# Performance work log

Measured on AMD Instinct MI355X. Metric: run time of the kernel, lower is better.

## Reference

```python
"""Hybrid streaming encoder trunk, one inference step (two request groups, shared weights).

Each of the DEPTH layers applies sandwich RMSNorm around two sub-layers.

Token-mixing sub-layer (parallel branches, Griffin-style gated merge):
  xn = RMSNorm(x); one combined input projection xn @ w_in gives columns for
  (a) differential attention: 8 heads, q1/q2/k1/k2 of width 64 and v of width 128,
      partial rotary (theta 5e5) on the first 16 dims of every 64-dim q/k component,
      block-causal chunk mask (CHUNK=64); weights = softmax1 - lambda * softmax2;
      per-head RMSNorm, times (1 - lambda_init);
  (b) GLA: 4 heads, key dim 128, value dim 256, low-rank (rank 16) forget gate
      log a = logsigmoid(.)/16, per-token causal recurrence S_t = diag(a_t) S_{t-1} + k_t^T v_t
      computed chunk-wise, per-head RMSNorm times swish output gate;
  (c) two D_MODEL-wide sigmoid merge gates.
  merged = sig(g_a) * o_attn + sig(g_b) * o_gla ; h = x + RMSNorm(merged @ w_o).
Channel sub-layer: u, g = RMSNorm(h) @ w_up; g -> causal depthwise conv (width 3);
  out = h + RMSNorm((gelu(conv(g)) * u) @ w_down).

Inputs:
  x_prompt (BATCH, SEQ, D_MODEL)     first frames of new streams, positions 0..SEQ-1
  x_sample (DEC_BATCH, DEC_SEQ, D_MODEL)  next frames, positions PAST_LEN..PAST_LEN+DEC_SEQ-1
  cache_k  (DEPTH, DEC_BATCH, PAST_LEN, DA_HEADS, 2*DA_HEAD_DIM)  rotated [k1|k2] rows
  cache_v  (DEPTH, DEC_BATCH, PAST_LEN, DA_HEADS, DA_V_DIM)
  state_gla  (DEPTH, DEC_BATCH, GLA_HEADS, GLA_DK, GLA_DV)
  state_conv (DEPTH, DEC_BATCH, CONV_W-1, D_FF)   last up-projected gate rows
  weights stacked with a leading DEPTH axis.
Output tuple:
  (y_prompt (BATCH, SEQ, D_MODEL),
   y_sample (DEC_BATCH, DEC_SEQ, D_MODEL),
   k_prompt (DEPTH, BATCH, SEQ, DA_HEADS, 2*DA_HEAD_DIM),
   v_prompt (DEPTH, BATCH, SEQ, DA_HEADS, DA_V_DIM),
   gla_prompt (DEPTH, BATCH, GLA_HEADS, GLA_DK, GLA_DV),
   conv_prompt (DEPTH, BATCH, CONV_W-1, D_FF),
   k_sample (DEPTH, DEC_BATCH, DEC_SEQ, DA_HEADS, 2*DA_HEAD_DIM),
   v_sample (DEPTH, DEC_BATCH, DEC_SEQ, DA_HEADS, DA_V_DIM),
   gla_sample (DEPTH, DEC_BATCH, GLA_HEADS, GLA_DK, GLA_DV),
   conv_sample (DEPTH, DEC_BATCH, CONV_W-1, D_FF))
"""
import math
import jax, jax.numpy as jnp
from jax import lax

D_MODEL = 1024
BATCH = 8
SEQ = 8192
DEPTH = 2
DEC_BATCH = 32
DEC_SEQ = 16
PAST_LEN = 2048

CHUNK = 64
Q_BLOCK = 128
DA_HEADS = 8
DA_HEAD_DIM = 64
DA_K_ROW = 2 * DA_HEAD_DIM
DA_V_DIM = 2 * DA_HEAD_DIM
ROPE_DIM = DA_HEAD_DIM // 4
ROPE_THETA = 500000.0
GLA_HEADS = 4
GLA_DK = D_MODEL // 2 // GLA_HEADS
GLA_DV = D_MODEL // GLA_HEADS
GLA_RANK = 16
GLA_GATE_NORM = 16.0
D_FF = 2816
CONV_W = 3
EPS = 1e-6
DA_QK = DA_HEADS * 2 * DA_HEAD_DIM
DA_V = DA_HEADS * DA_V_DIM
GLA_QK = GLA_HEADS * GLA_DK
GLA_V = GLA_HEADS * GLA_DV
D_IN = 2 * DA_QK + DA_V + 2 * GLA_QK + 2 * GLA_V + GLA_RANK + 2 * D_MODEL


def _rmsnorm(x, w):
    xf = x.astype(jnp.float32)
    y = xf * lax.rsqrt(jnp.mean(xf * xf, axis=-1, keepdims=True) + EPS)
    return (y * w.astype(jnp.float32)).astype(x.dtype)


def _rope(x, pos):
    half = ROPE_DIM // 2
    inv = ROPE_THETA ** (-jnp.arange(half, dtype=jnp.float32) * 2.0 / ROPE_DIM)
    ang = pos.astype(jnp.float32)[:, None] * inv[None, :]
    cos = jnp.cos(ang)[None, :, None, None, :].astype(x.dtype)
    sin = jnp.sin(ang)[None, :, None, None, :].astype(x.dtype)
    x1 = x[..., :half]
    x2 = x[..., half:ROPE_DIM]
    return jnp.concatenate([x1 * cos - x2 * sin, x2 * cos + x1 * sin, x[..., ROPE_DIM:]], axis=-1)


def _diff_weights(s, lam):
    p = jax.nn.softmax(s, axis=-1)
    return p[:, :, 0] - lam * p[:, :, 1]


def _diff_attn_prompt(q, k, v, lam):
    B, S = q.shape[0], q.shape[1]
    nb = S // Q_BLOCK
    qb = jnp.moveaxis(q.reshape(B, nb, Q_BLOCK, DA_HEADS, 2, DA_HEAD_DIM), 1, 0)
    kpos = jnp.arange(S)
    vf = v.astype(jnp.float32)
    scale = DA_HEAD_DIM ** -0.5

    def block(args):
        qi, bi = args
        s = jnp.einsum('bqhcd,bkhcd->bhcqk', qi, k).astype(jnp.float32) * scale
        qpos = bi * Q_BLOCK + jnp.arange(Q_BLOCK)
        limit = (qpos // CHUNK + 1) * CHUNK
        mask = kpos[None, :] < limit[:, None]
        s = jnp.where(mask, s, -jnp.inf)
        w = _diff_weights(s, lam)
        return jnp.einsum('bhqk,bkhd->bqhd', w, vf)

    o = lax.map(block, (qb, jnp.arange(nb)))
    return jnp.moveaxis(o, 0, 1).reshape(B, S, DA_HEADS, DA_V_DIM)


def _diff_attn_sample(q, k_all, v_all, lam):
    s = jnp.einsum('bqhcd,bkhcd->bhcqk', q, k_all).astype(jnp.float32) * (DA_HEAD_DIM ** -0.5)
    w = _diff_weights(s, lam)
    return jnp.einsum('bhqk,bkhd->bqhd', w, v_all.astype(jnp.float32))


def _gla_chunk(S, inp):
    q, k, v, g = inp
    C = q.shape[2]
    b = jnp.cumsum(g, axis=2)
    o_inter = jnp.einsum('bhtk,bhkv->bhtv', q * jnp.exp(b), S)
    causal = jnp.tril(jnp.ones((C, C), dtype=bool))
    rel = b[:, :, :, None, :] - b[:, :, None, :, :]
    decay = jnp.exp(jnp.where(causal[:, :, None], rel, -jnp.inf))
    A = jnp.sum(q[:, :, :, None, :] * k[:, :, None, :, :] * decay, axis=-1)
    o = o_inter + jnp.einsum('bhts,bhsv->bhtv', A, v)
    b_last = b[:, :, -1:, :]
    S_new = (jnp.exp(b_last[:, :, 0, :])[..., None] * S
             + jnp.einsum('bhsk,bhsv->bhkv', k * jnp.exp(b_last - b), v))
    return S_new, o


def _gla(q, k, v, g, S0):
    B, H, L = q.shape[0], q.shape[1], q.shape[2]
    C = CHUNK if L % CHUNK == 0 else L
    n = L // C

    def split(t):
        return jnp.moveaxis(t.reshape(B, H, n, C, t.shape[-1]), 2, 0)

    S, o = lax.scan(_gla_chunk, S0, (split(q), split(k), split(v), split(g)))
    o = jnp.moveaxis(o, 0, 2).reshape(B, H, L, GLA_DV)
    return o, S


def _layer(x, pos, kv_past, S0, conv_past, li, w_in, w_gk2, b_gk2, lq1, lk1, lq2, lk2,
           da_norm_w, gla_norm_w, w_o, pre_mix_w, post_mix_w, pre_ffn_w, post_ffn_w,
           w_up, conv_w, conv_b, w_down):
    B, L = x.shape[0], x.shape[1]
    f32 = jnp.float32
    xn = _rmsnorm(x, pre_mix_w)
    proj = xn @ w_in
    sizes = (DA_QK, DA_QK, DA_V, GLA_QK, GLA_QK, GLA_V, GLA_V, GLA_RANK, D_MODEL)
    cuts = []
    acc = 0
    for sz in sizes:
        acc += sz
        cuts.append(acc)
    qa, ka, va, qg, kg, vg, rg, lr, ga, gb = jnp.split(proj, cuts, axis=-1)

    qa = _rope(qa.reshape(B, L, DA_HEADS, 2, DA_HEAD_DIM), pos)
    ka = _rope(ka.reshape(B, L, DA_HEADS, 2, DA_HEAD_DIM), pos)
    va = va.reshape(B, L, DA_HEADS, DA_V_DIM)
    lam_init = 0.8 - 0.6 * math.exp(-0.3 * li)
    lam = (jnp.exp(jnp.sum(lq1.astype(f32) * lk1.astype(f32)))
           - jnp.exp(jnp.sum(lq2.astype(f32) * lk2.astype(f32))) + lam_init)
    if kv_past is None:
        oa = _diff_attn_prompt(qa, ka, va, lam)
    else:
        k_past, v_past = kv_past
        P = k_past.shape[1]
        k_all = jnp.concatenate(
            [k_past.reshape(B, P, DA_HEADS, 2, DA_HEAD_DIM).astype(ka.dtype), ka], axis=1)
        v_all = jnp.concatenate([v_past.astype(va.dtype), va], axis=1)
        oa = _diff_attn_sample(qa, k_all, v_all, lam)
    oa = (_rmsnorm(oa, da_norm_w) * (1.0 - lam_init)).reshape(B, L, D_MODEL).astype(x.dtype)
    new_k = ka.reshape(B, L, DA_HEADS, DA_K_ROW)
    new_v = va

    def heads(t, d):
        return t.reshape(B, L, GLA_HEADS, d).transpose(0, 2, 1, 3).astype(f32)

    gk = jax.nn.log_sigmoid((lr @ w_gk2 + b_gk2).astype(f32)) / GLA_GATE_NORM
    og, S_new = _gla(heads(qg, GLA_DK) * (GLA_DK ** -0.5), heads(kg, GLA_DK),
                     heads(vg, GLA_DV), heads(gk, GLA_DK), S0.astype(f32))
    og = og.transpose(0, 2, 1, 3)
    og = _rmsnorm(og, gla_norm_w) * jax.nn.silu(rg.astype(f32)).reshape(B, L, GLA_HEADS, GLA_DV)
    ob = og.reshape(B, L, D_MODEL).astype(x.dtype)

    merged = jax.nn.sigmoid(ga) * oa + jax.nn.sigmoid(gb) * ob
    h = x + _rmsnorm(merged @ w_o, post_mix_w)

    hn = _rmsnorm(h, pre_ffn_w)
    u, g = jnp.split(hn @ w_up, [D_FF], axis=-1)
    gpad = jnp.concatenate([conv_past.astype(g.dtype), g], axis=1)
    gc = conv_b + sum(conv_w[j] * gpad[:, j:j + L] for j in range(CONV_W))
    ffn = (jax.nn.gelu(gc, approximate=True) * u) @ w_down
    out = h + _rmsnorm(ffn, post_ffn_w)
    return out, new_k, new_v, S_new, gpad[:, -(CONV_W - 1):]


def setup_inputs(seed: int = 0) -> dict:
    key = jax.random.key(seed)
    ks = jax.random.split(key, 32)
    nrm = jax.random.normal
    f32 = jnp.float32
    return {
        "x_prompt": nrm(ks[0], (BATCH, SEQ, D_MODEL), f32),
        "x_sample": nrm(ks[1], (DEC_BATCH, DEC_SEQ, D_MODEL), f32),
        "cache_k": nrm(ks[2], (DEPTH, DEC_BATCH, PAST_LEN, DA_HEADS, DA_K_ROW), f32),
        "cache_v": nrm(ks[3], (DEPTH, DEC_BATCH, PAST_LEN, DA_HEADS, DA_V_DIM), f32),
        "state_gla": nrm(ks[4], (DEPTH, DEC_BATCH, GLA_HEADS, GLA_DK, GLA_DV), f32),
        "state_conv": nrm(ks[5], (DEPTH, DEC_BATCH, CONV_W - 1, D_FF), f32),
        "w_in": nrm(ks[6], (DEPTH, D_MODEL, D_IN), f32) * D_MODEL ** -0.5,
        "w_gk2": nrm(ks[7], (DEPTH, GLA_RANK, GLA_QK), f32) * GLA_RANK ** -0.5,
        "b_gk2": nrm(ks[8], (DEPTH, GLA_QK), f32) * 0.1,
        "lambda_q1": nrm(ks[9], (DEPTH, DA_HEAD_DIM), f32) * 0.1,
        "lambda_k1": nrm(ks[10], (DEPTH, DA_HEAD_DIM), f32) * 0.1,
        "lambda_q2": nrm(ks[11], (DEPTH, DA_HEAD_DIM), f32) * 0.1,
        "lambda_k2": nrm(ks[12], (DEPTH, DA_HEAD_DIM), f32) * 0.1,
        "da_norm_w": 1.0 + 0.05 * nrm(ks[13], (DEPTH, DA_V_DIM), f32),
        "gla_norm_w": 1.0 + 0.05 * nrm(ks[14], (DEPTH, GLA_DV), f32),
        "w_o": nrm(ks[15], (DEPTH, D_MODEL, D_MODEL), f32) * D_MODEL ** -0.5,
        "pre_mix_w": 1.0 + 0.05 * nrm(ks[16], (DEPTH, D_MODEL), f32),
        "post_mix_w": 1.0 + 0.05 * nrm(ks[17], (DEPTH, D_MODEL), f32),
        "pre_ffn_w": 1.0 + 0.05 * nrm(ks[18], (DEPTH, D_MODEL), f32),
        "post_ffn_w": 1.0 + 0.05 * nrm(ks[19], (DEPTH, D_MODEL), f32),
        "w_up": nrm(ks[20], (DEPTH, D_MODEL, 2 * D_FF), f32) * D_MODEL ** -0.5,
        "conv_w": nrm(ks[21], (DEPTH, CONV_W, D_FF), f32) * CONV_W ** -0.5,
        "conv_b": nrm(ks[22], (DEPTH, D_FF), f32) * 0.02,
        "w_down": nrm(ks[23], (DEPTH, D_FF, D_MODEL), f32) * D_FF ** -0.5,
    }


def reference(x_prompt, x_sample, cache_k, cache_v, state_gla, state_conv,
              w_in, w_gk2, b_gk2, lambda_q1, lambda_k1, lambda_q2, lambda_k2,
              da_norm_w, gla_norm_w, w_o, pre_mix_w, post_mix_w, pre_ffn_w, post_ffn_w,
              w_up, conv_w, conv_b, w_down):
    B, S = x_prompt.shape[0], x_prompt.shape[1]
    L = x_sample.shape[1]
    P = cache_k.shape[2]
    pos_p = jnp.arange(S)
    pos_s = P + jnp.arange(L)
    hp, hs = x_prompt, x_sample
    kp_l, vp_l, sp_l, cp_l = [], [], [], []
    ks_l, vs_l, ss_l, cs_l = [], [], [], []
    for li in range(DEPTH):
        params = (w_in[li], w_gk2[li], b_gk2[li], lambda_q1[li], lambda_k1[li],
                  lambda_q2[li], lambda_k2[li], da_norm_w[li], gla_norm_w[li], w_o[li],
                  pre_mix_w[li], post_mix_w[li], pre_ffn_w[li], post_ffn_w[li],
                  w_up[li], conv_w[li], conv_b[li], w_down[li])
        S0_p = jnp.zeros((B, GLA_HEADS, GLA_DK, GLA_DV), jnp.float32)
        conv0_p = jnp.zeros((B, CONV_W - 1, D_FF), x_prompt.dtype)
        hp, kp, vp, sp, cp = _layer(hp, pos_p, None, S0_p, conv0_p, li, *params)
        hs, kn, vn, sn, cn = _layer(hs, pos_s, (cache_k[li], cache_v[li]),
                                    state_gla[li], state_conv[li], li, *params)
        kp_l.append(kp); vp_l.append(vp); sp_l.append(sp); cp_l.append(cp)
        ks_l.append(kn); vs_l.append(vn); ss_l.append(sn.astype(state_gla.dtype)); cs_l.append(cn)
    return (hp, hs,
            jnp.stack(kp_l), jnp.stack(vp_l), jnp.stack(sp_l), jnp.stack(cp_l),
            jnp.stack(ks_l), jnp.stack(vs_l), jnp.stack(ss_l), jnp.stack(cs_l))
```

## Files before the change

kernel.hip:

```cpp
#include <hip/hip_runtime.h>
#include <cstdio>
#include <cstdint>
#include <cmath>
__device__ __forceinline__ int opaque_tid() { int t = threadIdx.x; asm volatile("" : "+v"(t)); return t; }
namespace pg8 {
#define PG8_LAS __attribute__((address_space(3)))
typedef unsigned short bf16_t;
typedef short bf16x8 __attribute__((ext_vector_type(8)));
typedef float f32x4 __attribute__((ext_vector_type(4)));
typedef unsigned u32x4 __attribute__((ext_vector_type(4)));
constexpr int BM = 256, BK = 64, HALF = 128, HTB = HALF * BK * 2  , STAGE_BYTES = 8 * HTB, NXCD = 8, WGM = 8;

__host__ __device__ __forceinline__ int lds_byte(int r, int c) { const int st = (r >> 4) * 2 + (c >> 5), rr = r & 15, cc = c & 31, ob = rr * 64 + cc * 2; return st * 1024 + (ob ^ (((ob >> 9) & 1) << 5)); }
__host__ __device__ __forceinline__ void stage_rc(int b, int& R, int& C) { const int st = b / 1024, sb = b % 1024, swz = sb ^ (((sb >> 9) & 1) << 5); R = (st >> 1) * 16 + swz / 64; C = (st & 1) * 32 + (swz % 64) / 2; }
__host__ __device__ __forceinline__ int perm32(int rho) { const int n = rho >> 4, i = rho & 15; return 8 * (i >> 2) + 4 * n + (i & 3); }

struct Unit { int pm, pn; };
struct Gemm { const __attribute__((address_space(1))) bf16_t* A; const __attribute__((address_space(1))) bf16_t* Bt; int M, N, K; };

struct StaticOrder {
    int nM, nN, nwg, G, c;
    __host__ __device__ void init(int M, int N, int G_, int c_) { nM = M / BM; nN = N / BM; nwg = nM * nN; G = G_; c = c_; }
    __host__ __device__ bool next(int i, Unit& u) const {
        const long L = (long)i * G + c; if (L >= nwg) return false;
        int wgid = (int)L; { const int q = nwg / NXCD, r = nwg % NXCD, xcd = wgid % NXCD, off = wgid / NXCD; wgid = (xcd < r ? xcd * (q + 1) : r * (q + 1) + (xcd - r) * q) + off; }
        const int nig = WGM * nN, gid = wgid / nig, fm = gid * WGM, gsz = (nM - fm) < WGM ? (nM - fm) : WGM;
        u.pm = fm + ((wgid % nig) % gsz); u.pn = (wgid % nig) / gsz; return true;
    }
    __device__ __forceinline__ void a_ready(const Unit&) const {}
    __device__ __forceinline__ void done(const Unit&) const {}
};

__device__ __forceinline__ unsigned cvt_pk_bf16(float lo, float hi) { unsigned r; asm volatile("v_cvt_pk_bf16_f32 %0, %1, %2" : "=v"(r) : "v"(lo), "v"(hi)); return r; }
template <class Epi, class Sched, bool ALIGN_EPI = false, bool SP2 = false>
__device__ __forceinline__ void gemm_phase(PG8_LAS unsigned char* lds, const Gemm g, const Sched& S, const Epi& E) {
    const int tid = opaque_tid(), wid = __builtin_amdgcn_readfirstlane(tid >> 6), lane = tid & 63, wr = wid >> 2, wc = wid & 3, fr = lane & 15, fq = lane >> 4;
    const int K = g.K, nt = K / BK;
    unsigned voffA[2], voffB[2];
#pragma unroll
    for (int i = 0; i < 2; ++i) { int R, C; stage_rc(tid * 16 + i * 8192, R, C); const int Rb = Epi::PERM ? ((R & ~31) + perm32(R & 31)) : R;
        voffA[i] = (unsigned)(R * K + C) * 2u; voffB[i] = (unsigned)(Rb * K + C) * 2u; }
    const size_t kstep = (size_t)(BK * 2);
    const size_t hstep = (size_t)HALF * K * 2;
    const size_t tstep = 2 * hstep;
    const unsigned ldsw = (unsigned)wid * 1024u;
    const int aoff = lds_byte(wr * 64 + fr, fq * 8), boff = lds_byte(wc * 32 + fr, fq * 8);
#define PG8_SA(b, h) (((b) * 2 + (h)) * HTB)
#define PG8_SB(b, h) ((4 + (b) * 2 + (h)) * HTB)
#define PG8_STAGE(bufoff, gbase, voff) do { _Pragma("unroll") for (int _i = 0; _i < 2; ++_i) \
        __builtin_amdgcn_global_load_lds((const unsigned*)((const char*)(gbase) + (voff)[_i]), (PG8_LAS unsigned*)(lds + (bufoff) + ldsw + _i * 8192), 16, 0, 0); } while (0)
#define PG8_LDA(dst, b, h) do { _Pragma("unroll") for (int m = 0; m < 4; ++m) _Pragma("unroll") for (int k = 0; k < 2; ++k) dst[m][k] = *(const PG8_LAS bf16x8*)(lds + PG8_SA(b, h) + aoff + m * 2048 + k * 1024); } while (0)
#define PG8_LDB(dst, b, h) do { _Pragma("unroll") for (int n = 0; n < 2; ++n) _Pragma("unroll") for (int k = 0; k < 2; ++k) dst[n][k] = *(const PG8_LAS bf16x8*)(lds + PG8_SB(b, h) + boff + n * 2048 + k * 1024); } while (0)
#define PG8_MMA(ai, bj, At, Bt) do { __builtin_amdgcn_s_setprio(1); _Pragma("unroll") for (int m = 0; m < 4; ++m) _Pragma("unroll") for (int n = 0; n < 2; ++n) _Pragma("unroll") for (int k = 0; k < 2; ++k) \
        acc[ai][bj][m][n] = __builtin_amdgcn_mfma_f32_16x16x32_bf16(Bt[n][k], At[m][k], acc[ai][bj][m][n], 0, 0, 0); __builtin_amdgcn_s_setprio(0); } while (0)
#define PG8_WAIT_V(n) asm volatile("s_waitcnt vmcnt(" #n ")" ::: "memory")
#define PG8_WAIT_L(n) asm volatile("s_waitcnt lgkmcnt(" #n ")" ::: "memory")
#define PG8_BAR __builtin_amdgcn_s_barrier()
#define PG8_SCHED __builtin_amdgcn_sched_barrier(0)
    Unit cur, nxt; int ui = 0;
    if (!S.next(0, cur)) return;
    f32x4 acc[2][2][4][2];
#pragma unroll
    for (int a = 0; a < 2; ++a)
#pragma unroll
        for (int b = 0; b < 2; ++b)
#pragma unroll
            for (int m = 0; m < 4; ++m)
#pragma unroll
                for (int n = 0; n < 2; ++n) acc[a][b][m][n] = (f32x4){0.f, 0.f, 0.f, 0.f};
    bf16x8 At[4][2], B0[2][2], B1[2][2];
    const char* cA = (const char*)g.A + (size_t)cur.pm * tstep; const char* cB = (const char*)g.Bt + (size_t)cur.pn * tstep;
    S.a_ready(cur);
    if constexpr (SP2) {
        PG8_STAGE(PG8_SB(0, 0), cB, voffB); PG8_STAGE(PG8_SB(0, 1), cB + hstep, voffB); PG8_STAGE(PG8_SA(0, 0), cA, voffA); PG8_STAGE(PG8_SA(0, 1), cA + hstep, voffA);
        if (wr == 1) PG8_BAR;
        PG8_WAIT_V(2); PG8_BAR;
        PG8_STAGE(PG8_SB(1, 0), cB + kstep, voffB); PG8_STAGE(PG8_SA(1, 0), cA + kstep, voffA); PG8_STAGE(PG8_SB(1, 1), cB + hstep + kstep, voffB);
        PG8_WAIT_V(6); PG8_BAR;
    } else {
        PG8_STAGE(PG8_SB(0, 0), cB, voffB); PG8_STAGE(PG8_SA(0, 0), cA, voffA); PG8_STAGE(PG8_SB(0, 1), cB + hstep, voffB); PG8_STAGE(PG8_SA(0, 1), cA + hstep, voffA);
        if (wr == 1) PG8_BAR;
        PG8_WAIT_V(4); PG8_BAR;
        PG8_STAGE(PG8_SB(1, 0), cB + kstep, voffB); PG8_STAGE(PG8_SA(1, 0), cA + kstep, voffA); PG8_STAGE(PG8_SB(1, 1), cB + hstep + kstep, voffB);
        PG8_WAIT_V(6); PG8_BAR;
    }
    for (;;) {
        const bool has_next = S.next(ui + 1, nxt);
        const char* nA = has_next ? (const char*)g.A + (size_t)nxt.pm * tstep : cA; const char* nB = has_next ? (const char*)g.Bt + (size_t)nxt.pn * tstep : cB;
        for (int t = 0; t < nt; t += 2) {
            const bool last = (t == nt - 2);
            const char* a1 = cA + (size_t)(t + 1) * kstep;
            const char* a2 = last ? nA : cA + (size_t)(t + 2) * kstep; const char* b2 = last ? nB : cB + (size_t)(t + 2) * kstep;
            const char* a3 = a2 + kstep; const char* b3 = b2 + kstep;
            if (last && has_next) S.a_ready(nxt);
            if constexpr (SP2) {
            PG8_LDB(B0, 0, 0); PG8_LDB(B1, 0, 1); PG8_SCHED; PG8_LDA(At, 0, 0); PG8_STAGE(PG8_SA(1, 1), a1 + hstep, voffA);
            PG8_WAIT_V(8); PG8_WAIT_L(0); PG8_BAR; PG8_MMA(0, 0, At, B0); PG8_MMA(0, 1, At, B1); PG8_BAR; PG8_SCHED;
            PG8_LDA(At, 0, 1); PG8_STAGE(PG8_SB(0, 0), b2, voffB); PG8_STAGE(PG8_SB(0, 1), b2 + hstep, voffB); PG8_STAGE(PG8_SA(0, 0), a2, voffA);
            PG8_WAIT_V(8); PG8_WAIT_L(0); PG8_BAR; PG8_MMA(1, 0, At, B0); PG8_MMA(1, 1, At, B1); PG8_BAR; PG8_SCHED;
            PG8_LDB(B0, 1, 0); PG8_LDB(B1, 1, 1); PG8_SCHED; PG8_LDA(At, 1, 0); PG8_STAGE(PG8_SA(0, 1), a2 + hstep, voffA);
            PG8_WAIT_V(8); PG8_WAIT_L(0); PG8_BAR; PG8_MMA(0, 0, At, B0); PG8_MMA(0, 1, At, B1); PG8_BAR; PG8_SCHED;
            PG8_LDA(At, 1, 1); PG8_STAGE(PG8_SB(1, 0), b3, voffB); PG8_STAGE(PG8_SB(1, 1), b3 + hstep, voffB); PG8_STAGE(PG8_SA(1, 0), a3, voffA);
            PG8_WAIT_V(8); PG8_WAIT_L(0); PG8_BAR; PG8_MMA(1, 0, At, B0); PG8_MMA(1, 1, At, B1); PG8_BAR; PG8_SCHED;
            } else {
            PG8_LDB(B0, 0, 0); PG8_SCHED; PG8_LDA(At, 0, 0); PG8_STAGE(PG8_SA(1, 1), a1 + hstep, voffA);
            PG8_WAIT_L(8); PG8_BAR; PG8_WAIT_L(0); PG8_MMA(0, 0, At, B0); PG8_BAR; PG8_SCHED;
            PG8_LDB(B1, 0, 1); PG8_STAGE(PG8_SB(0, 0), b2, voffB);
            PG8_BAR; PG8_WAIT_L(0); PG8_MMA(0, 1, At, B1); PG8_BAR;
            PG8_LDA(At, 0, 1); PG8_STAGE(PG8_SA(0, 0), a2, voffA);
            PG8_BAR; PG8_WAIT_L(0); PG8_MMA(1, 0, At, B0); PG8_BAR; PG8_SCHED;
            PG8_STAGE(PG8_SB(0, 1), b2 + hstep, voffB);
            PG8_WAIT_V(6); PG8_BAR; PG8_MMA(1, 1, At, B1); PG8_BAR;
            PG8_LDB(B0, 1, 0); PG8_SCHED; PG8_LDA(At, 1, 0); PG8_STAGE(PG8_SA(0, 1), a2 + hstep, voffA);
            PG8_WAIT_L(8); PG8_BAR; PG8_WAIT_L(0); PG8_MMA(0, 0, At, B0); PG8_BAR; PG8_SCHED;
            PG8_LDB(B1, 1, 1); PG8_STAGE(PG8_SB(1, 0), b3, voffB);
            PG8_BAR; PG8_WAIT_L(0); PG8_MMA(0, 1, At, B1); PG8_BAR;
            PG8_LDA(At, 1, 1); PG8_STAGE(PG8_SA(1, 0), a3, voffA);
            PG8_BAR; PG8_WAIT_L(0); PG8_MMA(1, 0, At, B0); PG8_BAR; PG8_SCHED;
            PG8_STAGE(PG8_SB(1, 1), b3 + hstep, voffB);
            PG8_WAIT_V(6); PG8_BAR; PG8_MMA(1, 1, At, B1); PG8_BAR;
            }
        }
        if constexpr (ALIGN_EPI) { if (wr == 0) PG8_BAR; }
        if constexpr (!Epi::AFTER_DRAIN) { E(acc, cur, wr, wc, fr, fq); S.done(cur); }
        if (!has_next) break;
#pragma unroll
        for (int a = 0; a < 2; ++a)
#pragma unroll
            for (int b = 0; b < 2; ++b)
#pragma unroll
                for (int m = 0; m < 4; ++m)
#pragma unroll
                    for (int n = 0; n < 2; ++n) acc[a][b][m][n] = (f32x4){0.f, 0.f, 0.f, 0.f};
        cur = nxt; cA = nA; cB = nB; ++ui;
        if constexpr (ALIGN_EPI) { if (wr == 1) PG8_BAR; }
    }
    PG8_WAIT_V(0);
    if constexpr (!ALIGN_EPI) { if (wr == 0) PG8_BAR; }
    PG8_BAR;
    if constexpr (Epi::AFTER_DRAIN) { E.fused(acc, cur, wr, wc, fr, fq, lds, wid, lane); S.done(cur); }
#undef PG8_SA
#undef PG8_SB
#undef PG8_STAGE
#undef PG8_LDA
#undef PG8_LDB
#undef PG8_MMA
#undef PG8_WAIT_V
#undef PG8_WAIT_L
#undef PG8_BAR
#undef PG8_SCHED
}
}

#define GAS __attribute__((address_space(1)))
#define LAS __attribute__((address_space(3)))
typedef unsigned short bf16;
typedef short bf16x8 __attribute__((ext_vector_type(8)));
typedef short s16x4 __attribute__((ext_vector_type(4)));
typedef float f32x4 __attribute__((ext_vector_type(4)));
typedef float f32x2 __attribute__((ext_vector_type(2)));
typedef float f32x16 __attribute__((ext_vector_type(16)));
typedef unsigned u32x4 __attribute__((ext_vector_type(4)));
typedef unsigned u32x2 __attribute__((ext_vector_type(2)));

constexpr int DM = 1024, NB = 8, SEQ = 8192, DEPTH = 2, DB = 32, DL = 16, PAST = 2048;
constexpr int MP = NB * SEQ;
constexpr int MS = DB * DL;
constexpr int MT = MP + MS;
constexpr int DFF = 2816, DIN = 8208, NIN = 8704;
constexpr float EPS = 1e-6f;
constexpr float C2 = 0.125f * 1.4426950408889634f;
constexpr int NWAVES = 8;

constexpr size_t O_Y = 0;
constexpr size_t O_KP = (size_t)MT * DM;
constexpr size_t O_VP = O_KP + (size_t)DEPTH * MP * DM;
constexpr size_t O_GP = O_VP + (size_t)DEPTH * MP * DM;
constexpr size_t O_CP = O_GP + (size_t)DEPTH * NB * 4 * 128 * 256;
constexpr size_t O_KS = O_CP + (size_t)DEPTH * NB * 2 * DFF;
constexpr size_t O_VS = O_KS + (size_t)DEPTH * MS * DM;
constexpr size_t O_GS = O_VS + (size_t)DEPTH * MS * DM;
constexpr size_t O_CS = O_GS + (size_t)DEPTH * DB * 4 * 128 * 256;
constexpr size_t O_END = O_CS + (size_t)DEPTH * DB * 2 * DFF;

constexpr size_t MiB = 1u << 20, HMiB = 1u << 19;
constexpr size_t WS_CTL = 0, CTL_ZERO_BYTES = 1 * MiB;
constexpr size_t WS_ROPE = 1 * MiB;
constexpr size_t WS_DG = 1 * MiB + HMiB;
constexpr size_t WS_W = 2 * MiB;
constexpr size_t W_IN = 0, W_O = 17 * MiB, W_UP = 19 * MiB, W_DN = 30 * MiB, W_LAYER = 35 * MiB + HMiB;
constexpr size_t WS_SLOC = 74 * MiB;
constexpr size_t UB = (size_t)MT * DM * 2;
constexpr size_t WS_XN = 112 * MiB;
constexpr size_t WS_QA = WS_XN + UB, WS_KA = WS_QA + UB, WS_VA = WS_KA + UB, WS_QG = WS_VA + UB, WS_KG = WS_QG + UB / 2, WS_VG = WS_KG + UB / 2,
                 WS_RG = WS_VG + UB, WS_GK = WS_RG + UB, WS_GA = WS_GK + UB / 2, WS_GB = WS_GA + UB, WS_PEND = WS_GB + UB;
constexpr size_t WS_UG = WS_QA;
constexpr size_t WS_ACT = WS_UG + (size_t)MT * 5632 * 2;
constexpr size_t WS_TMP = WS_PEND;
constexpr size_t WS_OA = WS_TMP + 2 * UB;
constexpr size_t WS_END = WS_OA + UB;
static_assert(WS_ACT + (size_t)MT * DFF * 2 <= WS_PEND, "ws overlay");
static_assert(WS_W + 2 * W_LAYER <= WS_SLOC && WS_SLOC + 32 * MiB <= WS_XN, "ws map");
constexpr int CW_BAR = 4096;

constexpr int RING_BYTES = 131072, MISC_OFF = RING_BYTES, LDS_BYTES = 147456;

__device__ __forceinline__ float bf2f(bf16 b) { return __uint_as_float((unsigned)b << 16); }
__device__ __forceinline__ float bflo(unsigned u) { return __uint_as_float(u << 16); }
__device__ __forceinline__ float bfhi(unsigned u) { return __uint_as_float(u & 0xffff0000u); }
typedef __bf16 bf16x2_t __attribute__((ext_vector_type(2)));
__device__ __forceinline__ unsigned pk2(float lo, float hi) { f32x2 v = {lo, hi}; bf16x2_t b = __builtin_convertvector(v, bf16x2_t); return __builtin_bit_cast(unsigned, b); }
__device__ __forceinline__ bf16 f2bf(float f) { return (bf16)(pk2(f, 0.f) & 0xffffu); }
template <int M> __device__ __forceinline__ float shx(float v) { return __int_as_float(__builtin_amdgcn_ds_swizzle(__float_as_int(v), 0x1F | (M << 10))); }
__device__ __forceinline__ float sum32x(float v) { auto r = __builtin_amdgcn_permlane32_swap(__float_as_uint(v), __float_as_uint(v), false, false); return __uint_as_float(r[0]) + __uint_as_float(r[1]); }
__device__ __forceinline__ float max32x(float v) { auto r = __builtin_amdgcn_permlane32_swap(__float_as_uint(v), __float_as_uint(v), false, false); return fmaxf(__uint_as_float(r[0]), __uint_as_float(r[1])); }
__device__ __forceinline__ float half_sum(float v) { v += shx<1>(v); v += shx<2>(v); v += shx<4>(v); v += shx<8>(v); v += shx<16>(v); return v; }
__device__ __forceinline__ float wave_sum(float v) { return sum32x(half_sum(v)); }
__device__ __forceinline__ float frcp(float x) { return __builtin_amdgcn_rcpf(x); }
__device__ __forceinline__ float frsq(float x) { return __builtin_amdgcn_rsqf(x); }
__device__ __forceinline__ float sigmoidf_(float x) { return frcp(1.0f + __expf(-x)); }
#define LDS_WAIT() asm volatile("s_waitcnt lgkmcnt(0)" ::: "memory")
#define VM_WAIT() asm volatile("s_waitcnt vmcnt(0)" ::: "memory")

struct EpiIn {
    static constexpr bool PERM = true, AFTER_DRAIN = false;
    GAS unsigned char* ws; GAS float* kout_p; GAS float* vout_p; GAS float* kout_s; GAS float* vout_s; const GAS float* rope; const GAS float* bgk;
    __device__ __forceinline__ void operator()(const pg8::f32x4 (&acc)[2][2][4][2], const pg8::Unit& u, int wr, int wc, int fr, int fq) const {
        const int pn = u.pn;
        const int row0 = u.pm * 256 + wr * 64 + fr;
        const bool sample = (u.pm >= 256);
        GAS bf16* dst; int ldc, tcol; int kind;
        if (pn < 4)       { dst = (GAS bf16*)(ws + WS_QA); ldc = 1024; tcol = pn * 256; kind = 0; }
        else if (pn < 8)  { dst = (GAS bf16*)(ws + WS_KA); ldc = 1024; tcol = (pn - 4) * 256; kind = 1; }
        else if (pn < 12) { dst = (GAS bf16*)(ws + WS_VA); ldc = 1024; tcol = (pn - 8) * 256; kind = 2; }
        else if (pn < 14) { dst = (GAS bf16*)(ws + WS_QG); ldc = 512; tcol = (pn - 12) * 256; kind = 3; }
        else if (pn < 16) { dst = (GAS bf16*)(ws + WS_KG); ldc = 512; tcol = (pn - 14) * 256; kind = 4; }
        else if (pn < 20) { dst = (GAS bf16*)(ws + WS_VG); ldc = 1024; tcol = (pn - 16) * 256; kind = 4; }
        else if (pn < 24) { dst = (GAS bf16*)(ws + WS_RG); ldc = 1024; tcol = (pn - 20) * 256; kind = 4; }
        else if (pn < 28) { dst = (GAS bf16*)(ws + WS_GA); ldc = 1024; tcol = (pn - 24) * 256; kind = 4; }
        else if (pn < 32) { dst = (GAS bf16*)(ws + WS_GB); ldc = 1024; tcol = (pn - 28) * 256; kind = 4; }
        else              { dst = (GAS bf16*)(ws + WS_GK); ldc = 512; tcol = (pn - 32) * 256; kind = 5; }
        const int colw = wc * 32 + 8 * fq;
        const bool do_rope = (kind <= 1) && ((wc & 1) == 0);
#pragma unroll
        for (int ai = 0; ai < 2; ++ai)
#pragma unroll
            for (int m = 0; m < 4; ++m) {
                const int row = row0 + ai * 128 + m * 16;
                const int pos = sample ? (PAST + (row & 15)) : (row & (SEQ - 1));
                f32x4 cs0 = {1.f, 1.f, 1.f, 1.f}, cs1 = cs0, sn0 = {0.f, 0.f, 0.f, 0.f}, sn1 = sn0;
                if (do_rope) { const GAS f32x4* rp = (const GAS f32x4*)(rope + (size_t)pos * 16); cs0 = rp[0]; cs1 = rp[1]; sn0 = rp[2]; sn1 = rp[3]; }
#pragma unroll
                for (int bj = 0; bj < 2; ++bj) {
                    f32x4 v0 = acc[ai][bj][m][0], v1 = acc[ai][bj][m][1];
                    const int col = tcol + bj * 128 + colw;
                    if (do_rope) {
                        f32x4 o0, o1;
#pragma unroll
                        for (int e = 0; e < 4; ++e) { o0[e] = shx<16>(v0[e]); o1[e] = shx<16>(v1[e]); }
                        if (fq == 0) { v0 = v0 * cs0 - o0 * sn0; v1 = v1 * cs1 - o1 * sn1; }
                        else if (fq == 1) { v0 = v0 * cs0 + o0 * sn0; v1 = v1 * cs1 + o1 * sn1; }
                    }
                    if (kind == 1 || kind == 2) {
                        GAS float* fo = sample ? ((kind == 1 ? kout_s : vout_s) + (size_t)(row - MP) * 1024 + col)
                                           : ((kind == 1 ? kout_p : vout_p) + (size_t)row * 1024 + col);
                        *(GAS f32x4*)fo = v0; *(GAS f32x4*)(fo + 4) = v1;
                    }
                    if (kind == 0) { v0 = v0 * C2; v1 = v1 * C2; }
                    if (kind == 3) { v0 = v0 * 0.08838834764831845f; v1 = v1 * 0.08838834764831845f; }
                    if (kind == 5) {
                        const f32x4 b0 = *(const GAS f32x4*)(bgk + col), b1 = *(const GAS f32x4*)(bgk + col + 4);
#pragma unroll
                        for (int e = 0; e < 4; ++e) {
                            float x = v0[e] + b0[e]; v0[e] = (fminf(x, 0.f) - __logf(1.f + __expf(-fabsf(x)))) * 0.0625f;
                            x = v1[e] + b1[e];       v1[e] = (fminf(x, 0.f) - __logf(1.f + __expf(-fabsf(x)))) * 0.0625f;
                        }
                    }
                    u32x4 w; w.x = pk2(v0[0], v0[1]); w.y = pk2(v0[2], v0[3]); w.z = pk2(v1[0], v1[1]); w.w = pk2(v1[2], v1[3]);
                    *(GAS u32x4*)(dst + (size_t)row * ldc + col) = w;
                }
            }
    }
};
struct EpiF32 {
    static constexpr bool PERM = true, AFTER_DRAIN = false;
    GAS float* O; int ldc;
    __device__ __forceinline__ void operator()(const pg8::f32x4 (&acc)[2][2][4][2], const pg8::Unit& u, int wr, int wc, int fr, int fq) const {
        const int row0 = u.pm * 256 + wr * 64 + fr, col0 = u.pn * 256 + wc * 32 + 8 * fq;
#pragma unroll
        for (int ai = 0; ai < 2; ++ai)
#pragma unroll
            for (int m = 0; m < 4; ++m) { GAS float* rowp = O + (size_t)(row0 + ai * 128 + m * 16) * ldc + col0;
#pragma unroll
                for (int bj = 0; bj < 2; ++bj) { *(GAS f32x4*)(rowp + bj * 128) = acc[ai][bj][m][0]; *(GAS f32x4*)(rowp + bj * 128 + 4) = acc[ai][bj][m][1]; } }
    }
};
struct EpiB16 {
    static constexpr bool PERM = true, AFTER_DRAIN = false;
    GAS bf16* O; int ldc;
    __device__ __forceinline__ void operator()(const pg8::f32x4 (&acc)[2][2][4][2], const pg8::Unit& u, int wr, int wc, int fr, int fq) const {
        const int row0 = u.pm * 256 + wr * 64 + fr, col0 = u.pn * 256 + wc * 32 + 8 * fq;
#pragma unroll
        for (int ai = 0; ai < 2; ++ai)
#pragma unroll
            for (int m = 0; m < 4; ++m) { GAS bf16* rowp = O + (size_t)(row0 + ai * 128 + m * 16) * ldc + col0;
#pragma unroll
                for (int bj = 0; bj < 2; ++bj) { const f32x4 v0 = acc[ai][bj][m][0], v1 = acc[ai][bj][m][1];
                    u32x4 w; w.x = pk2(v0[0], v0[1]); w.y = pk2(v0[2], v0[3]); w.z = pk2(v1[0], v1[1]); w.w = pk2(v1[2], v1[3]);
                    *(GAS u32x4*)(rowp + bj * 128) = w; } }
    }
};
#define XB_TMO      128
#define XB_XCNT(j)  (256  + 64 * (j))
#define XB_XSUB(j)  (1280 + 64 * (j))
#define XB_XGEN(j)  (2304 + 64 * (j))
#define XB_TOP      3328
#define XB_TOPGEN   3392
#define XCD_BAR_WORDS 3456
#define XB_SPIN_CAP (1u << 18)

__device__ __forceinline__ unsigned xb_ld(unsigned* p)              { return __hip_atomic_load(p, __ATOMIC_RELAXED, __HIP_MEMORY_SCOPE_AGENT); }
__device__ __forceinline__ unsigned xb_add(unsigned* p, unsigned v) { return __hip_atomic_fetch_add(p, v, __ATOMIC_RELAXED, __HIP_MEMORY_SCOPE_AGENT); }
__device__ __forceinline__ unsigned xb_xcc_id() { return (unsigned)__builtin_amdgcn_s_getreg((3 << 11) | 20) & 0xFu; }
#define XB_SPIN(cond, bar) do { unsigned _sp = 0; while (cond) { __builtin_amdgcn_s_sleep(1); \
    if ((++_sp & 255u) == 0u) { if (xb_ld(&(bar)[XB_TMO])) break; if (_sp > XB_SPIN_CAP) { atomicAdd(&(bar)[XB_TMO], 1u); break; } } } } while (0)

struct XcdBarrier {
    unsigned* bar; unsigned x;
    volatile LAS unsigned* st;
};

__device__ __forceinline__ XcdBarrier xcd_barrier_post(unsigned* bar, volatile LAS unsigned* st) {
    XcdBarrier b; b.bar = bar; b.x = xb_xcc_id(); b.st = st;
    if (threadIdx.x == 0) (void)xb_add(&bar[XB_XCNT(b.x)], 1u);
    return b;
}
__device__ __forceinline__ void xcd_barrier_complete(unsigned* bar, unsigned x, unsigned& nloc, unsigned& nx) {
    const unsigned G = gridDim.x * gridDim.y * gridDim.z;
    unsigned sum, cnt, mine, sp = 0u;
    for (;;) {
        sum = 0u; cnt = 0u; mine = 0u;
#pragma unroll
        for (unsigned j = 0; j < 16; ++j) { const unsigned c = xb_ld(&bar[XB_XCNT(j)]); sum += c; cnt += (c > 0u) ? 1u : 0u; mine = (j == x) ? c : mine; }
        if (sum == G) break;
        __builtin_amdgcn_s_sleep(1);
        if ((++sp & 255u) == 0u) { if (xb_ld(&bar[XB_TMO])) break; if (sp > XB_SPIN_CAP) { atomicAdd(&bar[XB_TMO], 1u); break; } }
    }
    nloc = mine > 0u ? mine : 1u; nx = cnt > 0u ? cnt : 1u;
}

__device__ __forceinline__ void xcd_barrier(const XcdBarrier& b) {
    asm volatile("s_waitcnt vmcnt(0)" ::: "memory");
    __syncthreads();
    if (threadIdx.x == 0) {
        unsigned* bar = b.bar;
        __builtin_amdgcn_s_waitcnt(0);
        unsigned nloc = b.st[0], nx = b.st[1];
        if (nloc == 0u) { xcd_barrier_complete(bar, b.x, nloc, nx); b.st[0] = nloc; b.st[1] = nx; }
        const unsigned old = xb_add(&bar[XB_XSUB(b.x)], 1u);
        const unsigned gen = old / nloc;
        if (old + 1u == (gen + 1u) * nloc) {
            __builtin_amdgcn_fence(__ATOMIC_RELEASE, "agent");
            asm volatile("s_waitcnt vmcnt(0)" ::: "memory");
            const unsigned og = xb_add(&bar[XB_TOP], 1u);
            const unsigned tg = og / nx;
            if (og + 1u == (tg + 1u) * nx) xb_add(&bar[XB_TOPGEN], 1u);
            else XB_SPIN(xb_ld(&bar[XB_TOPGEN]) == tg, bar);
            __builtin_amdgcn_fence(__ATOMIC_ACQUIRE, "agent");
            xb_add(&bar[XB_XGEN(b.x)], 1u);
            asm volatile("s_waitcnt vmcnt(0)" ::: "memory");
        } else {
            XB_SPIN(xb_ld(&bar[XB_XGEN(b.x)]) == gen, bar);
            __builtin_amdgcn_fence(__ATOMIC_ACQUIRE, "agent");
            asm volatile("s_waitcnt vmcnt(0)" ::: "memory");
        }
    }
    __syncthreads();
}

__device__ __noinline__ void xcd_barrier_ni(unsigned* bar, unsigned x, volatile LAS unsigned* st) { XcdBarrier b; b.bar = bar; b.x = x; b.st = st; xcd_barrier(b); }

struct Args { const float* in[24]; float* out; unsigned char* ws; float inv_freq[8]; int ph_lo, ph_hi; };
enum { I_XP = 0, I_XS, I_CK, I_CV, I_SG, I_SC, I_WIN, I_WGK2, I_BGK2, I_LQ1, I_LK1, I_LQ2, I_LK2, I_DANW, I_GLANW, I_WO, I_PREMIX, I_POSTMIX, I_PREFFN, I_POSTFFN, I_WUP, I_CONVW, I_CONVB, I_WDOWN };

__device__ __forceinline__ void transpose_item(const GAS float* W, int N, int K, GAS bf16* WT, LAS float* scr, int kb, int n0_src, int n0_dst, int lane, const GAS float* wg) {
    const int k0 = 64 * kb;
    if (wg == nullptr) {
#pragma unroll 8
        for (int i = 0; i < 32; ++i) { const int kk = 2 * i + (lane >> 5); scr[kk * 33 + (lane & 31)] = W[(size_t)(k0 + kk) * N + n0_src + (lane & 31)]; }
    } else {
        float g[16];
#pragma unroll
        for (int r = 0; r < 16; ++r) g[r] = wg[r * 512 + n0_src + (lane & 31)];
        for (int i = 0; i < 32; ++i) { const int kk = 2 * i + (lane >> 5); const GAS float* lr = W + (size_t)(k0 + kk) * N + 6144; float s = 0.f;
#pragma unroll
            for (int r = 0; r < 16; ++r) s += lr[r] * g[r];
            scr[kk * 33 + (lane & 31)] = s; }
    }
    LDS_WAIT(); asm volatile("" ::: "memory");
    const int c = lane & 7;
#pragma unroll
    for (int j = 0; j < 4; ++j) { const int n = (lane >> 3) + 8 * j; const LAS float* s = scr + (8 * c) * 33 + n;
        u32x4 o; o.x = pk2(s[0 * 33], s[1 * 33]); o.y = pk2(s[2 * 33], s[3 * 33]); o.z = pk2(s[4 * 33], s[5 * 33]); o.w = pk2(s[6 * 33], s[7 * 33]);
        *(GAS u32x4*)(WT + (size_t)(n0_dst + n) * K + k0 + 8 * c) = o; }
    LDS_WAIT(); asm volatile("" ::: "memory");
}
__device__ __forceinline__ void rms_row_to_bf16(const GAS float* xrow, const GAS float* w, GAS bf16* orow, int lane) {
    const GAS f32x4* xr = (const GAS f32x4*)xrow + lane; const GAS f32x4* wr = (const GAS f32x4*)w + lane;
    f32x4 v[4]; float s = 0.f;
#pragma unroll
    for (int j = 0; j < 4; ++j) { v[j] = xr[64 * j]; s += (v[j].x * v[j].x + v[j].y * v[j].y) + (v[j].z * v[j].z + v[j].w * v[j].w); }
    const float rstd = frsq(wave_sum(s) * (1.f / DM) + EPS);
    GAS u32x2* o8 = (GAS u32x2*)orow + lane;
#pragma unroll
    for (int j = 0; j < 4; ++j) { const f32x4 g = wr[64 * j]; u32x2 o; o.x = pk2(v[j].x * rstd * g.x, v[j].y * rstd * g.y); o.y = pk2(v[j].z * rstd * g.z, v[j].w * rstd * g.w); o8[64 * j] = o; }
}
__device__ __forceinline__ void sincos_acc(float angf, float& sn, float& cs) {
    const double a = (double)angf; const double k = rint(a * 0.15915494309189535); const double r = a - k * 6.283185307179586476925;
    const double r2 = r * r; double ts = 1.0, tc = 1.0, ss = 1.0, sc = 1.0;
#pragma unroll
    for (int n = 1; n <= 13; ++n) { tc = -tc * r2 / (double)((2 * n - 1) * (2 * n)); ts = -ts * r2 / (double)((2 * n) * (2 * n + 1)); sc += tc; ss += ts; }
    sn = (float)(ss * r); cs = (float)sc;
}

#define MFMA32(a, b, c) __builtin_amdgcn_mfma_f32_32x32x16_bf16((a), (b), (c), 0, 0, 0)
__device__ __forceinline__ int crow(int r, int hi) { return (r & 3) + 8 * (r >> 2) + 4 * hi; }
__device__ __forceinline__ s16x4 tr16(const LAS unsigned char* p) { return __builtin_bit_cast(s16x4, __builtin_amdgcn_ds_read_tr16_b64_v4i16((LAS s16x4*)p)); }
__device__ __forceinline__ bf16x8 cat8(s16x4 lo, s16x4 hi) { return (bf16x8){lo[0], lo[1], lo[2], lo[3], hi[0], hi[1], hi[2], hi[3]}; }
__device__ __forceinline__ u32x4 cvt8(f32x4 a, f32x4 b) { u32x4 w; w.x = pk2(a[0], a[1]); w.y = pk2(a[2], a[3]); w.z = pk2(b[0], b[1]); w.w = pk2(b[2], b[3]); return w; }

__device__ __forceinline__ void glds16(const GAS void* gsrc, unsigned lds_dst) { unsigned keep;
    asm volatile("s_mov_b32 %0, m0\n\ts_mov_b32 m0, %2\n\ts_nop 0\n\tglobal_load_lds_dwordx4 %1, off\n\ts_mov_b32 m0, %0" : "=&s"(keep) : "v"(gsrc), "s"(lds_dst) : "memory"); }
template <int MODE>
__device__ __forceinline__ void attn_unit(LAS unsigned char* lds, const GAS bf16* Q, const GAS bf16* Kb, const GAS bf16* Vb, GAS bf16* O, const GAS float* ck, const GAS float* cv,
                                          int b, int h, int qblk, float lam, float onem, const GAS float* normw) {
    const int tid = opaque_tid(), lane = tid & 63, w = __builtin_amdgcn_readfirstlane(tid >> 6), r32 = lane & 31, hi = lane >> 5;
    const int comp = w & 1, rg = w >> 1, half = w >> 2;
    int NT, my_nt; size_t qrow, orow0;
    if (MODE == 0) { NT = 2 * qblk + 2; my_nt = 2 * qblk + 1 + half; orow0 = (size_t)b * SEQ + qblk * 128 + rg * 32; qrow = orow0 + r32; }
    else { NT = 33; my_nt = (rg == 0) ? 33 : 0; orow0 = (size_t)MP + b * 16; qrow = orow0 + (r32 < 15 ? r32 : 15); }
    bf16x8 qr[4];
    { const GAS bf16* qp = Q + qrow * 1024 + h * 128 + comp * 64 + hi * 8;
#pragma unroll
      for (int s = 0; s < 4; ++s) qr[s] = *(const GAS bf16x8*)(qp + 16 * s); }
    asm volatile("" : "+v"(qr[0]), "+v"(qr[1]), "+v"(qr[2]), "+v"(qr[3]));
    LAS float* wsf = (LAS float*)(lds + 98304) + w * 64;
    f32x16 o[4];
#pragma unroll
    for (int d = 0; d < 4; ++d)
#pragma unroll
        for (int r = 0; r < 16; ++r) o[d][r] = 0.f;
    float mrow = 0.f, lrow = 0.f;
    u32x4 kst[2], vst[2];
    bf16x8 pw[4];
#pragma unroll
    for (int k = 0; k < 4; ++k) pw[k] = (bf16x8){0, 0, 0, 0, 0, 0, 0, 0};
    const int vrow_l = lane >> 2, vpc = lane & 3;
#define ATT_LOAD(t) do { \
        if (MODE == 0) { const size_t kr0 = (size_t)b * SEQ + 64 * (t); \
            _Pragma("unroll") for (int i = 0; i < 2; ++i) { const int p = w + 8 * i; \
                kst[i] = *(const GAS u32x4*)(Kb + (kr0 + lane) * 1024 + h * 128 + p * 8); \
                vst[i] = *(const GAS u32x4*)(Vb + (kr0 + 16 * (p & 3) + vrow_l) * 1024 + h * 128 + 32 * (p >> 2) + 8 * vpc); } } \
        else if ((t) < 32) { const size_t kr0 = (size_t)b * PAST + 64 * (t); \
            _Pragma("unroll") for (int i = 0; i < 2; ++i) { const int p = w + 8 * i; \
                const GAS float* kp = ck + ((kr0 + lane) * 8 + h) * 128 + p * 8; kst[i] = cvt8(*(const GAS f32x4*)kp, *(const GAS f32x4*)(kp + 4)); \
                const GAS float* vp = cv + ((kr0 + 16 * (p & 3) + vrow_l) * 8 + h) * 128 + 32 * (p >> 2) + 8 * vpc; vst[i] = cvt8(*(const GAS f32x4*)vp, *(const GAS f32x4*)(vp + 4)); } } \
        else { const size_t kr0 = (size_t)MP + b * 16; \
            _Pragma("unroll") for (int i = 0; i < 2; ++i) { const int p = w + 8 * i; const int vr = 16 * (p & 3) + vrow_l; \
                kst[i] = (lane < 16) ? *(const GAS u32x4*)(Kb + (kr0 + lane) * 1024 + h * 128 + p * 8) : (u32x4){0u, 0u, 0u, 0u}; \
                vst[i] = (vr < 16) ? *(const GAS u32x4*)(Vb + (kr0 + vr) * 1024 + h * 128 + 32 * (p >> 2) + 8 * vpc) : (u32x4){0u, 0u, 0u, 0u}; } } \
    } while (0)
#define ATT_STORE(bufo) do { _Pragma("unroll") for (int i = 0; i < 2; ++i) { const int p = w + 8 * i; \
        *(LAS u32x4*)(lds + (bufo) + p * 1024 + lane * 16) = kst[i]; *(LAS u32x4*)(lds + (bufo) + 16384 + p * 1024 + lane * 16) = vst[i]; } } while (0)
#define ATT_X(t, bo) do { \
        f32x16 p0, p1; \
        _Pragma("unroll") for (int r = 0; r < 16; ++r) { p0[r] = 0.f; p1[r] = 0.f; } \
        const LAS unsigned char* kb_ = lds + (bo) + kfo; \
        _Pragma("unroll") for (int s = 0; s < 4; ++s) { const bf16x8 a0 = *(const LAS bf16x8*)(kb_ + s * 2048), a1 = *(const LAS bf16x8*)(kb_ + s * 2048 + 512); \
            p0 = MFMA32(a0, qr[s], p0); p1 = MFMA32(a1, qr[s], p1); } \
        if (MODE == 1 && (t) == 32) { _Pragma("unroll") for (int r = 0; r < 16; ++r) { if (r >= 8) p0[r] = -INFINITY; p1[r] = -INFINITY; } } \
        float mx = fmaxf(p0[0], p1[0]); \
        _Pragma("unroll") for (int r = 1; r < 16; ++r) mx = fmaxf(mx, fmaxf(p0[r], p1[r])); \
        mx = max32x(mx); \
        if ((t) == 0) mrow = mx; \
        else if (__any(mx > mrow + 8.f)) { \
            const float mn = fmaxf(mrow, mx); const float f = __builtin_amdgcn_exp2f(mrow - mn); lrow *= f; mrow = mn; \
            if (hi == 0) wsf[r32] = f; \
            LDS_WAIT(); \
            _Pragma("unroll") for (int r = 0; r < 16; ++r) { const float fr_ = wsf[crow(r, hi)]; \
                _Pragma("unroll") for (int d = 0; d < 4; ++d) o[d][r] *= fr_; } } \
        float ls = 0.f; \
        _Pragma("unroll") for (int r = 0; r < 16; ++r) { p0[r] = __builtin_amdgcn_exp2f(p0[r] - mrow); p1[r] = __builtin_amdgcn_exp2f(p1[r] - mrow); ls += p0[r] + p1[r]; } \
        lrow += ls; \
        { u32x4 x; \
          x.x = pk2(p0[0], p0[1]); x.y = pk2(p0[2], p0[3]); x.z = pk2(p0[4], p0[5]); x.w = pk2(p0[6], p0[7]); pw[0] = __builtin_bit_cast(bf16x8, x); \
          x.x = pk2(p0[8], p0[9]); x.y = pk2(p0[10], p0[11]); x.z = pk2(p0[12], p0[13]); x.w = pk2(p0[14], p0[15]); pw[1] = __builtin_bit_cast(bf16x8, x); \
          x.x = pk2(p1[0], p1[1]); x.y = pk2(p1[2], p1[3]); x.z = pk2(p1[4], p1[5]); x.w = pk2(p1[6], p1[7]); pw[2] = __builtin_bit_cast(bf16x8, x); \
          x.x = pk2(p1[8], p1[9]); x.y = pk2(p1[10], p1[11]); x.z = pk2(p1[12], p1[13]); x.w = pk2(p1[14], p1[15]); pw[3] = __builtin_bit_cast(bf16x8, x); } \
    } while (0)
#define ATT_Y(bo) do { const LAS unsigned char* vb_ = lds + (bo) + vfo; \
        _Pragma("unroll") for (int d = 0; d < 4; ++d) { \
            _Pragma("unroll") for (int ks = 0; ks < 4; ++ks) { const s16x4 lo_ = tr16(vb_ + d * 4096 + ks * 1024), hh_ = tr16(vb_ + d * 4096 + ks * 1024 + 512); \
                o[d] = MFMA32(pw[ks], cat8(lo_, hh_), o[d]); } \
            __builtin_amdgcn_sched_barrier(0); } } while (0)
#define ATT_DMA(t, bufo) do { const size_t kr0 = (size_t)b * SEQ + 64 * (t); \
        _Pragma("unroll") for (int i = 0; i < 2; ++i) { const int p = w + 8 * i; \
            glds16(Kb + (kr0 + lane) * 1024 + h * 128 + p * 8, (unsigned)__builtin_amdgcn_readfirstlane((int)(lds0 + (bufo) + p * 1024))); \
            glds16(Vb + (kr0 + 16 * (p & 3) + vrow_l) * 1024 + h * 128 + 32 * (p >> 2) + 8 * vpc, (unsigned)__builtin_amdgcn_readfirstlane((int)(lds0 + (bufo) + 16384 + p * 1024))); } } while (0)
    const unsigned lds0 = (unsigned)(size_t)lds;
    if (MODE == 0) { ATT_DMA(0, 0); VM_WAIT(); } else { ATT_LOAD(0); ATT_STORE(0); }
    __syncthreads();
    const int kfo = (8 * comp + hi) * 1024 + r32 * 16;
    const int vfo = 16384 + ((lane >> 4) & 1) * 32 + (lane & 3) * 8 + (4 * hi + ((lane & 15) >> 2)) * 64;
    int b_prev = 0, b_cur = 0, b_next = 32768;
    const int NI = (MODE == 0) ? NT + 1 : NT;
    for (int i = 0; i < NI; ++i) {
        if (i + 1 < NT) { if (MODE == 0) { ATT_DMA(i + 1, b_next); } else { ATT_LOAD(i + 1); } }
        if (half == 0) { if (i < my_nt) { ATT_X(i, b_cur); ATT_Y(b_cur); } }
        else if (MODE == 0) { if (i >= 1) ATT_Y(b_prev); if (i < NT) ATT_X(i, b_cur); }
        if (MODE == 1 && i + 1 < NT) ATT_STORE(b_next);
        if (MODE == 0) VM_WAIT();
        __syncthreads();
        b_prev = b_cur; b_cur = b_next; b_next = (b_next == 65536) ? 0 : b_next + 32768;
    }
#undef ATT_LOAD
#undef ATT_STORE
#undef ATT_DMA
#undef ATT_X
#undef ATT_Y
    const bool active = (MODE == 0) || (rg == 0);
    if (active) {
        const float lt = sum32x(lrow);
        if (hi == 0) wsf[32 + r32] = lt;
        LDS_WAIT();
#pragma unroll
        for (int r = 0; r < 16; ++r) { const float il = frcp(wsf[32 + crow(r, hi)]);
#pragma unroll
            for (int d = 0; d < 4; ++d) o[d][r] *= il; }
    }
    LAS float* X = (LAS float*)lds;
    if (active && comp == 1) {
#pragma unroll
        for (int d = 0; d < 4; ++d)
#pragma unroll
            for (int r = 0; r < 16; ++r) X[((rg * 4 + d) * 16 + r) * 64 + lane] = o[d][r];
    }
    __syncthreads();
    if (active && comp == 0) {
        float nw[4];
#pragma unroll
        for (int d = 0; d < 4; ++d) nw[d] = normw[32 * d + r32];
#pragma unroll
        for (int r = 0; r < 16; ++r) {
            float ss = 0.f;
#pragma unroll
            for (int d = 0; d < 4; ++d) { const float x = o[d][r] - lam * X[((rg * 4 + d) * 16 + r) * 64 + lane]; o[d][r] = x; ss += x * x; }
            ss = half_sum(ss);
            const float rs = onem * frsq(ss * (1.0f / 128.0f) + EPS);
            const int rr = crow(r, hi);
            if (MODE == 0 || rr < 16) {
                GAS bf16* op = O + (orow0 + rr) * 1024 + h * 128 + r32;
#pragma unroll
                for (int d = 0; d < 4; ++d) op[32 * d] = f2bf(o[d][r] * rs * nw[d]);
            }
        }
    }
    __syncthreads();
}

constexpr int ATT_WSF = 131072 + 1024;
#define ASBAR() __builtin_amdgcn_sched_barrier(0)
#define APIN(x) asm volatile("" : "+v"(x))
__device__ __forceinline__ float max3f(float a, float b, float c) { float r; asm("v_max3_f32 %0, %1, %2, %3" : "=v"(r) : "v"(a), "v"(b), "v"(c)); return r; }
__device__ __forceinline__ void attn_prompt_unit(LAS unsigned char* lds, const GAS bf16* Q, const GAS bf16* Kb, const GAS bf16* Vb, GAS bf16* O,
                                                 int b, int h, int qblk, float lam, float onem, const GAS float* normw) {
    const int tid = opaque_tid(), lane = tid & 63, w = __builtin_amdgcn_readfirstlane(tid >> 6), r32 = lane & 31, hi = lane >> 5;
    const int comp = w & 1, rg = w >> 1, half = w >> 2;
    const int NT = 2 * qblk + 2, my_nt = NT - 1 + half;
    const size_t orow0 = (size_t)b * SEQ + qblk * 128 + rg * 32;
    bf16x8 qr[4];
    { const GAS bf16* qp = Q + (orow0 + r32) * 1024 + h * 128 + comp * 64 + hi * 8;
#pragma unroll
      for (int s = 0; s < 4; ++s) qr[s] = *(const GAS bf16x8*)(qp + 16 * s); }
    asm volatile("" : "+v"(qr[0]), "+v"(qr[1]), "+v"(qr[2]), "+v"(qr[3]));
    LAS float* wsf = (LAS float*)(lds + ATT_WSF) + w * 64;
    f32x16 o[4];
#pragma unroll
    for (int d = 0; d < 4; ++d)
#pragma unroll
        for (int r = 0; r < 16; ++r) o[d][r] = 0.f;
    float mrow = 0.f, lrow = 0.f;
    f32x16 pA0, pA1, pB0, pB1;
    const f32x16 zero16 = {0.f, 0.f, 0.f, 0.f, 0.f, 0.f, 0.f, 0.f, 0.f, 0.f, 0.f, 0.f, 0.f, 0.f, 0.f, 0.f};
    const unsigned lds0 = (unsigned)(size_t)lds;
    const int vrow_l = lane >> 2, vpc = lane & 3;
    const int kfo = (8 * comp + hi) * 1024 + r32 * 16;
    const int vfo = 16384 + ((lane >> 4) & 1) * 32 + (lane & 3) * 8 + (4 * hi + ((lane & 15) >> 2)) * 64;
    const GAS bf16* kg = Kb + ((size_t)b * SEQ + lane) * 1024 + h * 128 + w * 8;
    const GAS bf16* vg = Vb + ((size_t)b * SEQ + 16 * (w & 3) + vrow_l) * 1024 + h * 128 + 32 * (w >> 2) + 8 * vpc;
#define PA_DMA(t) do { const int so_ = ((t) & 3) * 32768; const size_t to_ = (size_t)(t) * 65536; \
        glds16(kg + to_, (unsigned)__builtin_amdgcn_readfirstlane((int)(lds0 + so_ + w * 1024))); \
        glds16(kg + to_ + 64, (unsigned)__builtin_amdgcn_readfirstlane((int)(lds0 + so_ + (w + 8) * 1024))); \
        glds16(vg + to_, (unsigned)__builtin_amdgcn_readfirstlane((int)(lds0 + so_ + 16384 + w * 1024))); \
        glds16(vg + to_ + 64, (unsigned)__builtin_amdgcn_readfirstlane((int)(lds0 + so_ + 16384 + (w + 8) * 1024))); } while (0)
#define PA_KF(so, j) (*(const LAS bf16x8*)(lds + (so) + kfo + ((j) >> 1) * 2048 + ((j) & 1) * 512))
#define PA_VF(so, g) cat8(tr16(lds + (so) + vfo + ((g) >> 2) * 4096 + ((g) & 3) * 1024), tr16(lds + (so) + vfo + ((g) >> 2) * 4096 + ((g) & 3) * 1024 + 512))
#define PA_SEL(P0, P1, e) (((e) < 16) ? P0[(e) & 15] : P1[(e) & 15])
#define PA_WAITBAR(n) asm volatile("s_waitcnt vmcnt(" #n ") lgkmcnt(0)\n\ts_barrier" ::: "memory")
#define PA_STEP(C0, C1, P0, P1, kso, vso, MASKED) do { \
        bf16x8 kf_[8]; bf16x8 vf_[16]; u32x4 pk_[4]; bool resc_ = false; \
        kf_[0] = PA_KF(kso, 0); kf_[1] = PA_KF(kso, 1); ASBAR(); \
        float sacc_ = P0[0] + P0[1]; \
        _Pragma("unroll") for (int j = 0; j < 8; ++j) { \
            if (j + 2 < 8) kf_[j + 2] = PA_KF(kso, j + 2); else vf_[j - 6] = PA_VF(vso, j - 6); \
            if (j == 0) C0 = MFMA32(kf_[j], qr[0], zero16); else if (j == 1) C1 = MFMA32(kf_[j], qr[0], zero16); \
            else if (j & 1) C1 = MFMA32(kf_[j], qr[j >> 1], C1); else C0 = MFMA32(kf_[j], qr[j >> 1], C0); \
            sacc_ += PA_SEL(P0, P1, 2 + 4 * j); sacc_ += PA_SEL(P0, P1, 3 + 4 * j); \
            if (j < 7) { sacc_ += PA_SEL(P0, P1, 4 + 4 * j); sacc_ += PA_SEL(P0, P1, 5 + 4 * j); } \
            APIN(sacc_); \
            pk_[j >> 1][(j & 1) * 2] = pk2(PA_SEL(P0, P1, 4 * j), PA_SEL(P0, P1, 4 * j + 1)); pk_[j >> 1][(j & 1) * 2 + 1] = pk2(PA_SEL(P0, P1, 4 * j + 2), PA_SEL(P0, P1, 4 * j + 3)); \
            APIN(pk_[j >> 1]); ASBAR(); } \
        lrow += sacc_; \
        if (MASKED) { _Pragma("unroll") for (int r = 0; r < 16; ++r) { C0[r] = -1.0e30f; C1[r] = -1.0e30f; } } \
        { float a_ = max3f(C0[0], C0[1], C1[0]), b_ = max3f(C0[2], C0[3], C1[1]); a_ = max3f(a_, C1[2], C1[3]); \
          _Pragma("unroll") for (int r = 4; r < 16; r += 4) { a_ = max3f(a_, C0[r], C0[r + 1]); b_ = max3f(b_, C0[r + 2], C0[r + 3]); a_ = max3f(a_, C1[r], C1[r + 1]); b_ = max3f(b_, C1[r + 2], C1[r + 3]); } \
          const float mx_ = max32x(fmaxf(a_, b_)); \
          if (__builtin_expect(__any(mx_ > mrow + 8.f), 0)) { const float mn_ = fmaxf(mrow, mx_); const float f_ = __builtin_amdgcn_exp2f(mrow - mn_); lrow *= f_; mrow = mn_; if (hi == 0) wsf[r32] = f_; resc_ = true; } } \
        ASBAR(); \
        _Pragma("unroll") for (int g = 0; g < 16; ++g) { \
            if (g + 2 < 16) vf_[g + 2] = PA_VF(vso, g + 2); \
            o[g >> 2] = MFMA32(__builtin_bit_cast(bf16x8, pk_[g & 3]), vf_[g], o[g >> 2]); \
            if (g < 8) { C0[2 * g] = __builtin_amdgcn_exp2f(C0[2 * g] - mrow); C0[2 * g + 1] = __builtin_amdgcn_exp2f(C0[2 * g + 1] - mrow); APIN(C0); } \
            else { C1[2 * g - 16] = __builtin_amdgcn_exp2f(C1[2 * g - 16] - mrow); C1[2 * g - 15] = __builtin_amdgcn_exp2f(C1[2 * g - 15] - mrow); APIN(C1); } \
            ASBAR(); } \
        if (resc_) { LDS_WAIT(); \
            _Pragma("unroll") for (int r = 0; r < 16; ++r) { const float fr_ = wsf[crow(r, hi)]; \
                _Pragma("unroll") for (int d = 0; d < 4; ++d) o[d][r] *= fr_; } } \
    } while (0)
#define PA_DRAIN(P0, P1, vso) do { float sacc_ = 0.f; \
        _Pragma("unroll") for (int r = 0; r < 16; ++r) sacc_ += P0[r] + P1[r]; \
        lrow += sacc_; u32x4 pk_[4]; \
        _Pragma("unroll") for (int k = 0; k < 4; ++k) { pk_[k][0] = pk2(PA_SEL(P0, P1, 8 * k), PA_SEL(P0, P1, 8 * k + 1)); pk_[k][1] = pk2(PA_SEL(P0, P1, 8 * k + 2), PA_SEL(P0, P1, 8 * k + 3)); \
            pk_[k][2] = pk2(PA_SEL(P0, P1, 8 * k + 4), PA_SEL(P0, P1, 8 * k + 5)); pk_[k][3] = pk2(PA_SEL(P0, P1, 8 * k + 6), PA_SEL(P0, P1, 8 * k + 7)); } \
        _Pragma("unroll") for (int g = 0; g < 16; ++g) o[g >> 2] = MFMA32(__builtin_bit_cast(bf16x8, pk_[g & 3]), PA_VF(vso, g), o[g >> 2]); } while (0)
#pragma unroll
    for (int r = 0; r < 16; ++r) { pB0[r] = 0.f; pB1[r] = 0.f; }
    mrow = -1.0e30f;
    PA_DMA(0); PA_DMA(1); PA_WAITBAR(4);
    for (int i = 0; i < NT; i += 2) {
        if (i + 2 < NT) PA_DMA(i + 2);
        PA_STEP(pA0, pA1, pB0, pB1, (i & 3) * 32768, ((i == 0 ? 0 : i - 1) & 3) * 32768, false);
        if (i + 2 < NT) PA_WAITBAR(4); else PA_WAITBAR(0);
        if (i + 3 < NT) PA_DMA(i + 3);
        PA_STEP(pB0, pB1, pA0, pA1, ((i + 1) & 3) * 32768, (i & 3) * 32768, (half == 0 && i + 2 == NT));
        if (i + 3 < NT) PA_WAITBAR(4); else PA_WAITBAR(0);
    }
    PA_DRAIN(pB0, pB1, ((NT - 1) & 3) * 32768);
    __syncthreads();
#undef PA_DMA
#undef PA_KF
#undef PA_VF
#undef PA_SEL
#undef PA_WAITBAR
#undef PA_STEP
#undef PA_DRAIN
    {
        const float lt = sum32x(lrow);
        if (hi == 0) wsf[32 + r32] = lt;
        LDS_WAIT();
#pragma unroll
        for (int r = 0; r < 16; ++r) { const float il = frcp(wsf[32 + crow(r, hi)]);
#pragma unroll
            for (int d = 0; d < 4; ++d) o[d][r] *= il; }
    }
    LAS float* X = (LAS float*)lds;
    if (comp == 1) {
#pragma unroll
        for (int d = 0; d < 4; ++d)
#pragma unroll
            for (int r = 0; r < 16; ++r) X[((rg * 4 + d) * 16 + r) * 64 + lane] = o[d][r];
    }
    __syncthreads();
    if (comp == 0) {
        float nw[4];
#pragma unroll
        for (int d = 0; d < 4; ++d) nw[d] = normw[32 * d + r32];
#pragma unroll
        for (int r = 0; r < 16; ++r) {
            float ss = 0.f;
#pragma unroll
            for (int d = 0; d < 4; ++d) { const float x = o[d][r] - lam * X[((rg * 4 + d) * 16 + r) * 64 + lane]; o[d][r] = x; ss += x * x; }
            ss = half_sum(ss);
            const float rs = onem * frsq(ss * (1.0f / 128.0f) + EPS);
            GAS bf16* op = O + (orow0 + crow(r, hi)) * 1024 + h * 128 + r32;
#pragma unroll
            for (int d = 0; d < 4; ++d) op[32 * d] = f2bf(o[d][r] * rs * nw[d]);
        }
    }
    __syncthreads();
}

constexpr int G_QET = 0, G_KET = 24576, G_KDT = 49152, G_VIM = 67584, G_AM = 100352, G_TOT = 109568, G_DV = 113664, G_SSQ = 114176, G_END = 116224;
static_assert(G_END <= RING_BYTES, "gla lds");
struct GlaP { const GAS bf16* QG; const GAS bf16* KG; const GAS bf16* VG; const GAS bf16* GK; const GAS bf16* RG; const GAS bf16* GA; const GAS bf16* GB; const GAS bf16* OA; GAS bf16* MG; const GAS float* gnw; };

template <bool FULL, int MODE>
__device__ __forceinline__ void gla_run(LAS unsigned char* lds, const GlaP& P, size_t m0, int h, int nch, f32x16 (&S)[4], float& dsum0, float& dsum1) {
    const int tid = opaque_tid(), lane = tid & 63, w = __builtin_amdgcn_readfirstlane(tid >> 6), r32 = lane & 31, hi = lane >> 5;
    const int trq = ((lane >> 4) & 1) * 32 + (lane & 3) * 8, q4 = (lane & 15) >> 2;
    unsigned gq[8], qv[8], kv[8]; u32x4 vpre[4];
    unsigned lo_g = (unsigned)((8 * w) * 1024 + 4 * lane), lo_v = (unsigned)((lane >> 2) * 2048 + w * 64 + (lane & 3) * 16);
#define GLA_LOADS(chn) do { const size_t mcn = m0 + (size_t)(chn) * 64; asm volatile("" : "+v"(lo_g), "+v"(lo_v)); \
        const GAS char* gkb = (const GAS char*)(P.GK + mcn * 512 + h * 128); const GAS char* qgb = (const GAS char*)(P.QG + mcn * 512 + h * 128); const GAS char* kgb = (const GAS char*)(P.KG + mcn * 512 + h * 128); \
        const GAS char* vgb = (const GAS char*)(P.VG + mcn * 1024 + h * 256); \
        _Pragma("unroll") for (int i = 0; i < 8; ++i) { const bool valid = (MODE == 0) || (8 * w + i < 16); \
            gq[i] = valid ? *(const GAS unsigned*)(gkb + i * 1024 + lo_g) : 0u; if (FULL) qv[i] = valid ? *(const GAS unsigned*)(qgb + i * 1024 + lo_g) : 0u; kv[i] = valid ? *(const GAS unsigned*)(kgb + i * 1024 + lo_g) : 0u; } \
        _Pragma("unroll") for (int i = 0; i < 4; ++i) { const int s = (lane >> 2) + 16 * i; const bool valid = (MODE == 0) || (s < 16); \
            vpre[i] = valid ? *(const GAS u32x4*)(vgb + i * 32768 + lo_v) : (u32x4){0u, 0u, 0u, 0u}; } } while (0)
    GLA_LOADS(0);
    for (int ch = 0; ch < nch; ++ch) {
        const size_t mc = m0 + (size_t)ch * 64;
        {
            float b0[8], b1[8];
#pragma unroll
            for (int i = 0; i < 8; ++i) { b0[i] = bflo(gq[i]); b1[i] = bfhi(gq[i]); }
#pragma unroll
            for (int i = 1; i < 8; ++i) { b0[i] += b0[i - 1]; b1[i] += b1[i - 1]; }
            LAS float* TOT = (LAS float*)(lds + G_TOT);
            *(LAS f32x2*)(TOT + w * 128 + 2 * lane) = (f32x2){b0[7], b1[7]};
            __syncthreads();
            float p0 = 0.f, p1 = 0.f, t0 = 0.f, t1 = 0.f;
#pragma unroll
            for (int ww = 0; ww < 8; ++ww) { const f32x2 tv = *(const LAS f32x2*)(TOT + ww * 128 + 2 * lane); if (ww < w) { p0 += tv.x; p1 += tv.y; } t0 += tv.x; t1 += tv.y; }
            u32x4 qe0, qe1, ke0, ke1, kd0, kd1;
#pragma unroll
            for (int i = 0; i < 8; i += 2) {
                float v[12];
#pragma unroll
                for (int j = 0; j < 2; ++j) {
                    const float ba = b0[i + j] + p0, bb = b1[i + j] + p1;
                    const float ka = bflo(kv[i + j]), kb_ = bfhi(kv[i + j]);
                    v[8 + j] = ka * __expf(t0 - ba); v[10 + j] = kb_ * __expf(t1 - bb);
                    if (FULL) { const float qa = bflo(qv[i + j]), qb = bfhi(qv[i + j]);
                        v[j] = qa * __expf(ba); v[2 + j] = qb * __expf(bb); v[4 + j] = ka * __expf(-ba); v[6 + j] = kb_ * __expf(-bb); }
                }
                if (FULL) { qe0[i >> 1] = pk2(v[0], v[1]); qe1[i >> 1] = pk2(v[2], v[3]); ke0[i >> 1] = pk2(v[4], v[5]); ke1[i >> 1] = pk2(v[6], v[7]); }
                kd0[i >> 1] = pk2(v[8], v[9]); kd1[i >> 1] = pk2(v[10], v[11]);
            }
            const int c0 = 2 * lane;
            if (FULL) {
                *(LAS u32x4*)(lds + G_QET + c0 * 192 + w * 16) = qe0; *(LAS u32x4*)(lds + G_QET + (c0 + 1) * 192 + w * 16) = qe1;
                *(LAS u32x4*)(lds + G_KET + c0 * 192 + w * 16) = ke0; *(LAS u32x4*)(lds + G_KET + (c0 + 1) * 192 + w * 16) = ke1;
            }
            *(LAS u32x4*)(lds + G_KDT + c0 * 144 + w * 16) = kd0; *(LAS u32x4*)(lds + G_KDT + (c0 + 1) * 144 + w * 16) = kd1;
            if (w == 0) { *(LAS f32x2*)((LAS float*)(lds + G_DV) + c0) = (f32x2){__expf(t0), __expf(t1)}; }
            dsum0 += t0; dsum1 += t1;
#pragma unroll
            for (int i = 0; i < 4; ++i) { const int s = (lane >> 2) + 16 * i; *(LAS u32x4*)(lds + G_VIM + w * 4096 + s * 64 + (lane & 3) * 16) = vpre[i]; }
            if (ch + 1 < nch) GLA_LOADS(ch + 1);
        }
        asm volatile("s_waitcnt lgkmcnt(0)\n\ts_barrier" ::: "memory");
        f32x16 o[2];
        if (FULL) {
            if (w < 3) {
                const int tb = (w + 1) >> 1, sb = w >> 1;
                f32x16 c;
#pragma unroll
                for (int r = 0; r < 16; ++r) c[r] = 0.f;
                const int tro = trq + (8 * hi + q4) * 192;
#pragma unroll
                for (int ks = 0; ks < 8; ++ks) {
                    const LAS unsigned char* ap = lds + G_KET + tro + ks * 16 * 192 + sb * 64; const LAS unsigned char* bp = lds + G_QET + tro + ks * 16 * 192 + tb * 64;
                    c = MFMA32(cat8(tr16(ap), tr16(ap + 4 * 192)), cat8(tr16(bp), tr16(bp + 4 * 192)), c);
                }
                const int t = 32 * tb + r32;
#pragma unroll
                for (int g = 0; g < 4; ++g) { const int s0 = 32 * sb + 8 * g + 4 * hi; float x[4];
#pragma unroll
                    for (int e = 0; e < 4; ++e) x[e] = (s0 + e <= t) ? c[4 * g + e] : 0.f;
                    *(LAS u32x2*)(lds + G_AM + t * 144 + s0 * 2) = (u32x2){pk2(x[0], x[1]), pk2(x[2], x[3])}; }
            } else if (w == 3) {
#pragma unroll
                for (int g = 0; g < 4; ++g) *(LAS u32x2*)(lds + G_AM + r32 * 144 + (32 + 8 * g + 4 * hi) * 2) = (u32x2){0u, 0u};
            }
            asm volatile("s_waitcnt lgkmcnt(0)\n\ts_barrier" ::: "memory");
        }
        bf16x8 vf[4];
        { const LAS unsigned char* vp = lds + G_VIM + w * 4096 + trq + (8 * hi + q4) * 64;
#pragma unroll
          for (int ss = 0; ss < 4; ++ss) vf[ss] = cat8(tr16(vp + ss * 1024), tr16(vp + ss * 1024 + 256)); }
        if (FULL) {
#pragma unroll
            for (int tb = 0; tb < 2; ++tb)
#pragma unroll
                for (int r = 0; r < 16; ++r) o[tb][r] = 0.f;
            const int trk = trq + (4 * hi + q4) * 192;
#pragma unroll
            for (int kb = 0; kb < 4; ++kb)
#pragma unroll
                for (int s2 = 0; s2 < 2; ++s2) {
                    u32x4 x; x.x = pk2(S[kb][8 * s2 + 0], S[kb][8 * s2 + 1]); x.y = pk2(S[kb][8 * s2 + 2], S[kb][8 * s2 + 3]); x.z = pk2(S[kb][8 * s2 + 4], S[kb][8 * s2 + 5]); x.w = pk2(S[kb][8 * s2 + 6], S[kb][8 * s2 + 7]);
                    const bf16x8 bS = __builtin_bit_cast(bf16x8, x);
#pragma unroll
                    for (int tb = 0; tb < 2; ++tb) { const LAS unsigned char* ap = lds + G_QET + trk + (32 * kb + 16 * s2) * 192 + tb * 64;
                        o[tb] = MFMA32(cat8(tr16(ap), tr16(ap + 8 * 192)), bS, o[tb]); }
                }
#pragma unroll
            for (int ss = 0; ss < 4; ++ss)
#pragma unroll
                for (int tb = 0; tb < 2; ++tb) { const bf16x8 a = *(const LAS bf16x8*)(lds + G_AM + (32 * tb + r32) * 144 + (16 * ss + 8 * hi) * 2);
                    o[tb] = MFMA32(a, vf[ss], o[tb]); }
        }
#pragma unroll
        for (int kb = 0; kb < 4; ++kb) {
#pragma unroll
            for (int g = 0; g < 4; ++g) { const f32x4 d4 = *(const LAS f32x4*)((LAS float*)(lds + G_DV) + 32 * kb + 8 * g + 4 * hi);
#pragma unroll
                for (int e = 0; e < 4; ++e) S[kb][4 * g + e] *= d4[e]; }
#pragma unroll
            for (int ss = 0; ss < 4; ++ss) { const bf16x8 a = *(const LAS bf16x8*)(lds + G_KDT + (32 * kb + r32) * 144 + (16 * ss + 8 * hi) * 2);
                S[kb] = MFMA32(a, vf[ss], S[kb]); }
        }
        if (FULL) {
            asm volatile("s_waitcnt lgkmcnt(0)\n\ts_barrier" ::: "memory");
            LAS float* OST = (LAS float*)lds;
#pragma unroll
            for (int tb = 0; tb < 2; ++tb)
#pragma unroll
                for (int r = 0; r < 16; ++r) OST[(32 * tb + crow(r, hi)) * 256 + 32 * w + r32] = o[tb][r];
            u32x4 erg[2], ega[2], egb[2], eoa[2];
            unsigned lo_e = (unsigned)((((MODE == 0) ? (tid >> 5) : ((tid >> 5) & 15)) * 1024 + 8 * (tid & 31)) * 2);
#define GLA_ELOADS(i0) do { asm volatile("" : "+v"(lo_e)); _Pragma("unroll") for (int i = 0; i < 2; ++i) { \
                const size_t ub = ((mc + ((MODE == 0) ? 16 * ((i0) + i) : 0)) * 1024 + h * 256) * 2; \
                erg[i] = *(const GAS u32x4*)((const GAS char*)P.RG + ub + lo_e); ega[i] = *(const GAS u32x4*)((const GAS char*)P.GA + ub + lo_e); \
                egb[i] = *(const GAS u32x4*)((const GAS char*)P.GB + ub + lo_e); eoa[i] = *(const GAS u32x4*)((const GAS char*)P.OA + ub + lo_e); } } while (0)
            GLA_ELOADS(0);
            asm volatile("s_waitcnt lgkmcnt(0)\n\ts_barrier" ::: "memory");
#pragma unroll
            for (int i0 = 0; i0 < 4; i0 += 2) {
#pragma unroll
              for (int i = 0; i < 2; ++i) {
                const int idx = tid + 512 * (i0 + i), t = idx >> 5, c8 = idx & 31;
                const f32x4 oa4 = *(const LAS f32x4*)(OST + t * 256 + 8 * c8), ob4 = *(const LAS f32x4*)(OST + t * 256 + 8 * c8 + 4);
                float ssq = (oa4.x * oa4.x + oa4.y * oa4.y) + (oa4.z * oa4.z + oa4.w * oa4.w) + (ob4.x * ob4.x + ob4.y * ob4.y) + (ob4.z * ob4.z + ob4.w * ob4.w);
                ssq = half_sum(ssq);
                const float rstd = frsq(ssq * (1.0f / 256.0f) + EPS);
                if (MODE == 0 || t < 16) {
                    const size_t off = (mc + t) * 1024 + h * 256 + 8 * c8;
                    const f32x4 gw0 = *(const GAS f32x4*)(P.gnw + 8 * c8), gw1 = *(const GAS f32x4*)(P.gnw + 8 * c8 + 4);
                    float ov[8] = {oa4.x, oa4.y, oa4.z, oa4.w, ob4.x, ob4.y, ob4.z, ob4.w}; float gwv[8] = {gw0.x, gw0.y, gw0.z, gw0.w, gw1.x, gw1.y, gw1.z, gw1.w};
                    float res[8];
#pragma unroll
                    for (int e = 0; e < 8; ++e) {
                        const unsigned ru = erg[i][e >> 1], gau = ega[i][e >> 1], gbu = egb[i][e >> 1], oau = eoa[i][e >> 1];
                        const float rv = (e & 1) ? bfhi(ru) : bflo(ru), gav = (e & 1) ? bfhi(gau) : bflo(gau), gbv = (e & 1) ? bfhi(gbu) : bflo(gbu), oav = (e & 1) ? bfhi(oau) : bflo(oau);
                        const float og = ov[e] * rstd * gwv[e] * (rv * sigmoidf_(rv));
                        res[e] = sigmoidf_(gav) * oav + sigmoidf_(gbv) * og;
                    }
                    u32x4 mo; mo.x = pk2(res[0], res[1]); mo.y = pk2(res[2], res[3]); mo.z = pk2(res[4], res[5]); mo.w = pk2(res[6], res[7]);
                    *(GAS u32x4*)(P.MG + off) = mo;
                }
              }
              if (i0 == 0) { asm volatile("" ::: "memory"); GLA_ELOADS(2); }
            }
#undef GLA_ELOADS
        }
        asm volatile("s_waitcnt lgkmcnt(0)\n\ts_barrier" ::: "memory");
    }
#undef GLA_LOADS
}
__device__ __forceinline__ void gla_store_state(GAS float* p, const f32x16 (&S)[4], int w, int r32, int hi) {
    unsigned off = (unsigned)(4 * hi * 256 + 32 * w + r32);
#pragma unroll
    for (int kb = 0; kb < 4; ++kb)
#pragma unroll
        for (int g4 = 0; g4 < 4; ++g4) {
#pragma unroll
            for (int e = 0; e < 4; ++e) p[off + e * 256] = S[kb][4 * g4 + e];
            off += 8 * 256; asm volatile("" : "+v"(off)); }
}
__device__ __forceinline__ void gla_load_state(const GAS float* p, f32x16 (&S)[4], int w, int r32, int hi) {
    unsigned off = (unsigned)(4 * hi * 256 + 32 * w + r32);
#pragma unroll
    for (int kb = 0; kb < 4; ++kb)
#pragma unroll
        for (int g4 = 0; g4 < 4; ++g4) {
#pragma unroll
            for (int e = 0; e < 4; ++e) S[kb][4 * g4 + e] = p[off + e * 256];
            off += 8 * 256; asm volatile("" : "+v"(off)); }
}

__device__ __forceinline__ void rowpass(const GAS float* tmp, const GAS float* xin_p, const GAS float* xin_s, GAS float* xout, const GAS float* wpost, const GAS float* wnext, GAS bf16* xn, int gw, int ngw, int lane) {
    for (int m = gw; m < MT; m += ngw) {
        const GAS f32x4* tr = (const GAS f32x4*)(tmp + (size_t)m * DM) + lane;
        const GAS float* xrow = (m < MP) ? xin_p + (size_t)m * DM : xin_s + (size_t)(m - MP) * DM;
        const GAS f32x4* xr = (const GAS f32x4*)xrow + lane;
        f32x4 tv[4], xv[4]; float s = 0.f;
#pragma unroll
        for (int j = 0; j < 4; ++j) { tv[j] = tr[64 * j]; xv[j] = xr[64 * j]; s += (tv[j].x * tv[j].x + tv[j].y * tv[j].y) + (tv[j].z * tv[j].z + tv[j].w * tv[j].w); }
        const float r1 = frsq(wave_sum(s) * (1.f / DM) + EPS);
        float s2 = 0.f;
#pragma unroll
        for (int j = 0; j < 4; ++j) { const f32x4 g = *((const GAS f32x4*)wpost + lane + 64 * j); xv[j] = xv[j] + tv[j] * r1 * g; s2 += (xv[j].x * xv[j].x + xv[j].y * xv[j].y) + (xv[j].z * xv[j].z + xv[j].w * xv[j].w); }
        GAS f32x4* orow = (GAS f32x4*)(xout + (size_t)m * DM) + lane;
#pragma unroll
        for (int j = 0; j < 4; ++j) orow[64 * j] = xv[j];
        if (xn) {
            const float r2 = frsq(wave_sum(s2) * (1.f / DM) + EPS);
            GAS u32x2* o8 = (GAS u32x2*)(xn + (size_t)m * DM) + lane;
#pragma unroll
            for (int j = 0; j < 4; ++j) { const f32x4 g = *((const GAS f32x4*)wnext + lane + 64 * j); u32x2 o; o.x = pk2(xv[j].x * r2 * g.x, xv[j].y * r2 * g.y); o.y = pk2(xv[j].z * r2 * g.z, xv[j].w * r2 * g.w); o8[64 * j] = o; }
        }
    }
}
__device__ __forceinline__ float gelu_tanh(float x) {
    const float u = 0.7978845608028654f * (x + 0.044715f * x * x * x);
    const float e = __expf(2.f * u);
    const float th = 1.f - 2.f * frcp(e + 1.f);
    return 0.5f * x * (1.f + th);
}
__device__ __forceinline__ void act_pass(const GAS bf16* UG, GAS bf16* ACT, const GAS float* convw, const GAS float* convb, const GAS float* sconv  ,
                                         GAS float* cout_p, GAS float* cout_s, int vcu, int G, int tid) {
    if (tid >= DFF / 8) return;
    const int c = tid * 8;
    float w0[8], w1[8], w2[8], cb[8];
#pragma unroll
    for (int e = 0; e < 8; ++e) { w0[e] = convw[c + e]; w1[e] = convw[DFF + c + e]; w2[e] = convw[2 * DFF + c + e]; cb[e] = convb[c + e]; }
    for (int strip = vcu; strip < MT / 16; strip += G) {
        const int m0 = strip * 16; const bool sample = (m0 >= MP);
        float gm2[8], gm1[8];
        if (sample) { const int b = (m0 - MP) >> 4; const GAS float* sc = sconv + (size_t)b * 2 * DFF + c;
#pragma unroll
            for (int e = 0; e < 8; ++e) { gm2[e] = sc[e]; gm1[e] = sc[DFF + e]; } }
        else if ((m0 & (SEQ - 1)) == 0) {
#pragma unroll
            for (int e = 0; e < 8; ++e) { gm2[e] = 0.f; gm1[e] = 0.f; } }
        else { const u32x4 a = *(const GAS u32x4*)(UG + (size_t)(m0 - 2) * 5632 + DFF + c), bq = *(const GAS u32x4*)(UG + (size_t)(m0 - 1) * 5632 + DFF + c);
#pragma unroll
            for (int e = 0; e < 4; ++e) { gm2[2 * e] = bflo(a[e]); gm2[2 * e + 1] = bfhi(a[e]); gm1[2 * e] = bflo(bq[e]); gm1[2 * e + 1] = bfhi(bq[e]); } }
#pragma unroll 4
        for (int i = 0; i < 16; ++i) {
            const size_t m = (size_t)m0 + i;
            const u32x4 uu = *(const GAS u32x4*)(UG + m * 5632 + c), gg = *(const GAS u32x4*)(UG + m * 5632 + DFF + c);
            float g0[8], res[8];
#pragma unroll
            for (int e = 0; e < 4; ++e) { g0[2 * e] = bflo(gg[e]); g0[2 * e + 1] = bfhi(gg[e]); }
#pragma unroll
            for (int e = 0; e < 8; ++e) { const float uv = (e & 1) ? bfhi(uu[e >> 1]) : bflo(uu[e >> 1]);
                const float gc = cb[e] + w0[e] * gm2[e] + w1[e] * gm1[e] + w2[e] * g0[e]; res[e] = gelu_tanh(gc) * uv; gm2[e] = gm1[e]; gm1[e] = g0[e]; }
            u32x4 o; o.x = pk2(res[0], res[1]); o.y = pk2(res[2], res[3]); o.z = pk2(res[4], res[5]); o.w = pk2(res[6], res[7]);
            *(GAS u32x4*)(ACT + m * DFF + c) = o;
        }
        if (sample) { const int b = (m0 - MP) >> 4; GAS float* co = cout_s + (size_t)b * 2 * DFF + c;
#pragma unroll
            for (int e = 0; e < 8; ++e) { co[e] = gm2[e]; co[DFF + e] = gm1[e]; } }
        else if ((m0 & (SEQ - 1)) == SEQ - 16) { const int b = m0 >> 13; GAS float* co = cout_p + (size_t)b * 2 * DFF + c;
#pragma unroll
            for (int e = 0; e < 8; ++e) { co[e] = gm2[e]; co[DFF + e] = gm1[e]; } }
    }
}

__global__ void __launch_bounds__(NWAVES * 64, 2) mega_fwd(Args args) {
#define AIN(i) ((const GAS float*)args.in[i])
    extern __shared__ __attribute__((aligned(16))) unsigned char lds_raw[];
    LAS unsigned char* lds = (LAS unsigned char*)lds_raw;
    volatile LAS unsigned* MISC = (volatile LAS unsigned*)(lds + MISC_OFF);
    const int tid0 = threadIdx.x;
    const int G0 = gridDim.x; const int bx0 = blockIdx.x; const int vcu0 = (G0 % 8 == 0) ? (bx0 % 8) * (G0 / 8) + bx0 / 8 : bx0;
    GAS unsigned char* ws0 = (GAS unsigned char*)args.ws;
#define OPQ() GAS unsigned char* ws = ws0; GAS float* out = out0; asm volatile("" : "+s"(ws), "+s"(out)); int G = G0, bx = bx0, vcu = vcu0; asm volatile("" : "+s"(G), "+s"(bx), "+s"(vcu)); const int NGW = G * NWAVES; (void)NGW; (void)bx; const int tid = opaque_tid(), lane = tid & 63, wave = __builtin_amdgcn_readfirstlane(tid >> 6), gw = vcu * NWAVES + wave; (void)gw; (void)lane
#define GRID_BAR() xcd_barrier_ni(bar.bar, bar.x, bar.st)
    for (int u = tid0; u < (LDS_BYTES - MISC_OFF) / 4; u += NWAVES * 64) ((LAS unsigned*)(lds + MISC_OFF))[u] = 0u;
    __syncthreads();
    XcdBarrier bar = xcd_barrier_post((unsigned*)args.ws + CW_BAR, MISC + 8);
    (void)args.ph_lo;
#ifndef PHMASK
#define PHMASK 0xfffff
#endif
#define IN(k) true
#define EN(i) ((PHMASK >> (i)) & 1)
#ifndef REPMASK
#define REPMASK 0
#endif
#define REP(i) ((REPMASK >> (i)) & 1)
#ifndef NOFOLD
#define NOFOLD 0
#endif
    GAS float* const out0 = (GAS float*)args.out;

    if (EN(0) && IN(0)) { OPQ(); GAS bf16* const XN = (GAS bf16*)(ws + WS_XN);
        LAS float* scr = (LAS float*)(lds + wave * 16384);
        for (int li = 0; li < DEPTH; ++li) {
            GAS unsigned char* wl = ws + WS_W + (size_t)li * W_LAYER;
            const GAS float* w_in = AIN(I_WIN) + (size_t)li * DM * DIN; const GAS float* w_gk2 = AIN(I_WGK2) + (size_t)li * 16 * 512;
            const GAS float* w_o = AIN(I_WO) + (size_t)li * DM * DM; const GAS float* w_up = AIN(I_WUP) + (size_t)li * DM * 2 * DFF; const GAS float* w_dn = AIN(I_WDOWN) + (size_t)li * DFF * DM;
            constexpr int IT_IN = (NIN / 32) * 16, IT_O = 32 * 16, IT_UP = (2 * DFF / 32) * 16, IT_DN = 32 * (DFF / 64);
            for (int it = gw; it < IT_IN + IT_O + IT_UP + IT_DN; it += NGW) {
                int r = it;
                if (r < IT_IN) { const int nb = r >> 4, kb = r & 15;
                    if (nb < 192) transpose_item(w_in, DIN, DM, (GAS bf16*)(wl + W_IN), scr, kb, 32 * nb, 32 * nb, lane, nullptr);
                    else if (nb < 256) transpose_item(w_in, DIN, DM, (GAS bf16*)(wl + W_IN), scr, kb, 32 * nb + 16, 32 * nb, lane, nullptr);
                    else transpose_item(w_in, DIN, DM, (GAS bf16*)(wl + W_IN), scr, kb, 32 * (nb - 256), 32 * nb, lane, w_gk2);
                    continue; }
                r -= IT_IN;
                if (r < IT_O) { transpose_item(w_o, DM, DM, (GAS bf16*)(wl + W_O), scr, r & 15, 32 * (r >> 4), 32 * (r >> 4), lane, nullptr); continue; }
                r -= IT_O;
                if (r < IT_UP) { transpose_item(w_up, 2 * DFF, DM, (GAS bf16*)(wl + W_UP), scr, r & 15, 32 * (r >> 4), 32 * (r >> 4), lane, nullptr); continue; }
                r -= IT_UP;
                { const int nb = r / (DFF / 64), kb = r % (DFF / 64); transpose_item(w_dn, DM, DFF, (GAS bf16*)(wl + W_DN), scr, kb, 32 * nb, 32 * nb, lane, nullptr); }
            }
        }
        for (int i = vcu * 512 + tid; i < SEQ * 8; i += G * 512) { const int pos = i >> 3, f = i & 7; float sn, cs; sincos_acc((float)pos * args.inv_freq[f], sn, cs);
            ((GAS float*)(ws + WS_ROPE))[pos * 16 + f] = cs; ((GAS float*)(ws + WS_ROPE))[pos * 16 + 8 + f] = sn; }
        for (int m = gw; m < MT; m += NGW) { const GAS float* xrow = (m < MP) ? AIN(I_XP) + (size_t)m * DM : AIN(I_XS) + (size_t)(m - MP) * DM;
            rms_row_to_bf16(xrow, AIN(I_PREMIX), XN + (size_t)m * DM, lane); }
        GRID_BAR();
    }

    for (int li = 0; li < DEPTH; ++li) {
        const int pb = 1 + li * 16;
        if (EN(1) && IN(pb + 0)) { OPQ(); GAS unsigned char* wl = ws + WS_W + (size_t)li * W_LAYER; GAS bf16* const XN = (GAS bf16*)(ws + WS_XN); const GAS float* rope = (const GAS float*)(ws + WS_ROPE);
          for (int rep = 0; rep < ((REP(1) && li == 0) ? 2 : 1); ++rep) {
            pg8::Gemm g{(const GAS pg8::bf16_t*)XN, (const GAS pg8::bf16_t*)(wl + W_IN), MT, NIN, DM}; pg8::StaticOrder S; S.init(MT, NIN, G, bx);
            EpiIn E{ws, out + O_KP + (size_t)li * MP * DM, out + O_VP + (size_t)li * MP * DM, out + O_KS + (size_t)li * MS * DM, out + O_VS + (size_t)li * MS * DM, rope, AIN(I_BGK2) + li * 512};
            pg8::gemm_phase<EpiIn, pg8::StaticOrder, true, true>(lds, g, S, E);
            GRID_BAR();
          }
        }
        if (EN(2) && IN(pb + 1)) { OPQ(); GAS unsigned char* wl = ws + WS_W + (size_t)li * W_LAYER; GAS bf16* const XN = (GAS bf16*)(ws + WS_XN); const GAS float* rope = (const GAS float*)(ws + WS_ROPE);
          for (int rep = 0; rep < ((REP(2) && li == 0) ? 2 : 1); ++rep) {
            float lam, onem;
            { const float a = wave_sum(AIN(I_LQ1)[li * 64 + lane] * AIN(I_LK1)[li * 64 + lane]), c = wave_sum(AIN(I_LQ2)[li * 64 + lane] * AIN(I_LK2)[li * 64 + lane]);
              const float lam_init = 0.8f - 0.6f * expf(-0.3f * (float)li); lam = expf(a) - expf(c) + lam_init; onem = 1.0f - lam_init; }
            const GAS bf16* QA = (const GAS bf16*)(ws + WS_QA); const GAS bf16* KA = (const GAS bf16*)(ws + WS_KA); const GAS bf16* VA = (const GAS bf16*)(ws + WS_VA);
            const GAS float* nw = AIN(I_DANW) + li * 128;
            for (int rp = 0; rp < ((REP(10) && li == 0) ? 2 : 1); ++rp)
            if (EN(10)) for (int un = vcu; un < DB * 8; un += G)
                attn_unit<1>(lds, QA, KA, VA, (GAS bf16*)(ws + WS_OA), AIN(I_CK) + (size_t)li * DB * PAST * DM, AIN(I_CV) + (size_t)li * DB * PAST * DM, un >> 3, un & 7, 0, lam, onem, nw);
            for (int rp = 0; rp < ((REP(11) && li == 0) ? 2 : 1); ++rp)
            if (EN(11)) for (int it = vcu; it < 256; it += G) {
                GlaP P{(const GAS bf16*)(ws + WS_QG), (const GAS bf16*)(ws + WS_KG), (const GAS bf16*)(ws + WS_VG), (const GAS bf16*)(ws + WS_GK), nullptr, nullptr, nullptr, nullptr, nullptr, nullptr};
                f32x16 S[4];
#pragma unroll
                for (int kb = 0; kb < 4; ++kb)
#pragma unroll
                    for (int r = 0; r < 16; ++r) S[kb][r] = 0.f;
                float ds0 = 0.f, ds1 = 0.f;
                const int bh = it >> 3, grp = it & 7;
                gla_run<false, 0>(lds, P, (size_t)(bh >> 2) * SEQ + grp * 1024, bh & 3, 16, S, ds0, ds1);
                gla_store_state((GAS float*)(ws + WS_SLOC) + (size_t)it * 32768, S, wave, lane & 31, lane >> 5);
                if (wave == 0) { GAS float* dg = (GAS float*)(ws + WS_DG) + it * 128 + 2 * lane; dg[0] = __expf(ds0); dg[1] = __expf(ds1); }
            }
            if (EN(12)) for (int pi = vcu; pi < 2048; pi += G) {
                const int bh = (pi % 256) >> 2, s = (pi & 3) + 4 * (pi / 256);
                attn_prompt_unit(lds, QA, KA, VA, (GAS bf16*)(ws + WS_OA), bh >> 3, bh & 7, 63 - s, lam, onem, nw);
                attn_prompt_unit(lds, QA, KA, VA, (GAS bf16*)(ws + WS_OA), bh >> 3, bh & 7, s, lam, onem, nw);
            }
            GRID_BAR();
          }
        }
        if (EN(3) && IN(pb + 2)) { OPQ(); GAS unsigned char* wl = ws + WS_W + (size_t)li * W_LAYER; GAS bf16* const XN = (GAS bf16*)(ws + WS_XN); const GAS float* rope = (const GAS float*)(ws + WS_ROPE);
          for (int rep = 0; rep < ((REP(3) && li == 0) ? 2 : 1); ++rep) {
            GlaP P{(const GAS bf16*)(ws + WS_QG), (const GAS bf16*)(ws + WS_KG), (const GAS bf16*)(ws + WS_VG), (const GAS bf16*)(ws + WS_GK), (const GAS bf16*)(ws + WS_RG), (const GAS bf16*)(ws + WS_GA), (const GAS bf16*)(ws + WS_GB),
                   (const GAS bf16*)(ws + WS_OA), (GAS bf16*)(ws + WS_QA), AIN(I_GLANW) + li * 256};
            const int r32 = lane & 31, hh = lane >> 5;
            if (EN(13)) for (int it = vcu; it < 256; it += G) {
                const int bh = it >> 3, grp = it & 7;
                f32x16 S[4];
#pragma unroll
                for (int kb = 0; kb < 4; ++kb)
#pragma unroll
                    for (int r = 0; r < 16; ++r) S[kb][r] = 0.f;
                for (int j = 0; j < (NOFOLD ? 0 : grp); ++j) {
                    const GAS float* dg = (const GAS float*)(ws + WS_DG) + (size_t)(bh * 8 + j) * 128 + 4 * hh; const GAS float* sl = (const GAS float*)(ws + WS_SLOC) + (size_t)(bh * 8 + j) * 32768;
                    unsigned off = (unsigned)(4 * hh * 256 + 32 * wave + r32);
#pragma unroll
                    for (int kb = 0; kb < 4; ++kb)
#pragma unroll
                        for (int g4 = 0; g4 < 4; ++g4) { const f32x4 d4 = *(const GAS f32x4*)(dg + 32 * kb + 8 * g4);
#pragma unroll
                            for (int e = 0; e < 4; ++e) S[kb][4 * g4 + e] = S[kb][4 * g4 + e] * d4[e] + sl[off + e * 256];
                            off += 8 * 256; asm volatile("" : "+v"(off)); }
                }
                float ds0 = 0.f, ds1 = 0.f;
                gla_run<true, 0>(lds, P, (size_t)(bh >> 2) * SEQ + grp * 1024, bh & 3, 16, S, ds0, ds1);
                if (grp == 7) gla_store_state(out + O_GP + ((size_t)li * 32 + bh) * 32768, S, wave, r32, hh);
            }
            if (EN(14)) for (int it = vcu; it < DB * 4; it += G) {
                const int b = it >> 2, h = it & 3;
                const GAS float* s0 = AIN(I_SG) + ((size_t)li * DB * 4 + it) * 32768;
                f32x16 S[4];
                gla_load_state(s0, S, wave, r32, hh);
                float ds0 = 0.f, ds1 = 0.f;
                gla_run<true, 1>(lds, P, (size_t)MP + b * 16, h, 1, S, ds0, ds1);
                gla_store_state(out + O_GS + ((size_t)li * DB * 4 + it) * 32768, S, wave, r32, hh);
            }
            GRID_BAR();
          }
        }
        if (EN(4) && IN(pb + 3)) { OPQ(); GAS unsigned char* wl = ws + WS_W + (size_t)li * W_LAYER; GAS bf16* const XN = (GAS bf16*)(ws + WS_XN); const GAS float* rope = (const GAS float*)(ws + WS_ROPE);
          for (int rep = 0; rep < ((REP(4) && li == 0) ? 2 : 1); ++rep) {
            pg8::Gemm g{(const GAS pg8::bf16_t*)(ws + WS_QA), (const GAS pg8::bf16_t*)(wl + W_O), MT, DM, DM}; pg8::StaticOrder S; S.init(MT, DM, G, bx);
            EpiF32 E{(GAS float*)(ws + WS_TMP), DM};
            pg8::gemm_phase<EpiF32, pg8::StaticOrder, true, true>(lds, g, S, E);
            GRID_BAR();
          }
        }
        if (EN(5) && IN(pb + 4)) { OPQ(); GAS unsigned char* wl = ws + WS_W + (size_t)li * W_LAYER; GAS bf16* const XN = (GAS bf16*)(ws + WS_XN); const GAS float* rope = (const GAS float*)(ws + WS_ROPE);
          for (int rep = 0; rep < ((REP(5) && li == 0) ? 2 : 1); ++rep) {
            rowpass((const GAS float*)(ws + WS_TMP), li == 0 ? AIN(I_XP) : out, li == 0 ? AIN(I_XS) : out + (size_t)MP * DM, out,
                    AIN(I_POSTMIX) + li * DM, AIN(I_PREFFN) + li * DM, XN, gw, NGW, lane);
            GRID_BAR();
          }
        }
        if (EN(6) && IN(pb + 5)) { OPQ(); GAS unsigned char* wl = ws + WS_W + (size_t)li * W_LAYER; GAS bf16* const XN = (GAS bf16*)(ws + WS_XN); const GAS float* rope = (const GAS float*)(ws + WS_ROPE);
          for (int rep = 0; rep < ((REP(6) && li == 0) ? 2 : 1); ++rep) {
            pg8::Gemm g{(const GAS pg8::bf16_t*)XN, (const GAS pg8::bf16_t*)(wl + W_UP), MT, 2 * DFF, DM}; pg8::StaticOrder S; S.init(MT, 2 * DFF, G, bx);
            EpiB16 E{(GAS bf16*)(ws + WS_UG), 2 * DFF};
            pg8::gemm_phase<EpiB16, pg8::StaticOrder, true, true>(lds, g, S, E);
            GRID_BAR();
          }
        }
        if (EN(7) && IN(pb + 6)) { OPQ(); GAS unsigned char* wl = ws + WS_W + (size_t)li * W_LAYER; GAS bf16* const XN = (GAS bf16*)(ws + WS_XN); const GAS float* rope = (const GAS float*)(ws + WS_ROPE);
          for (int rep = 0; rep < ((REP(7) && li == 0) ? 2 : 1); ++rep) {
            act_pass((const GAS bf16*)(ws + WS_UG), (GAS bf16*)(ws + WS_ACT), AIN(I_CONVW) + (size_t)li * 3 * DFF, AIN(I_CONVB) + (size_t)li * DFF, AIN(I_SC) + (size_t)li * DB * 2 * DFF,
                     out + O_CP + (size_t)li * NB * 2 * DFF, out + O_CS + (size_t)li * DB * 2 * DFF, vcu, G, tid);
            GRID_BAR();
          }
        }
        if (EN(8) && IN(pb + 7)) { OPQ(); GAS unsigned char* wl = ws + WS_W + (size_t)li * W_LAYER; GAS bf16* const XN = (GAS bf16*)(ws + WS_XN); const GAS float* rope = (const GAS float*)(ws + WS_ROPE);
          for (int rep = 0; rep < ((REP(8) && li == 0) ? 2 : 1); ++rep) {
            pg8::Gemm g{(const GAS pg8::bf16_t*)(ws + WS_ACT), (const GAS pg8::bf16_t*)(wl + W_DN), MT, DM, DFF}; pg8::StaticOrder S; S.init(MT, DM, G, bx);
            EpiF32 E{(GAS float*)(ws + WS_TMP), DM};
            pg8::gemm_phase<EpiF32, pg8::StaticOrder, true, true>(lds, g, S, E);
            GRID_BAR();
          }
        }
        if (EN(9) && IN(pb + 8)) { OPQ(); GAS unsigned char* wl = ws + WS_W + (size_t)li * W_LAYER; GAS bf16* const XN = (GAS bf16*)(ws + WS_XN); const GAS float* rope = (const GAS float*)(ws + WS_ROPE);
            const bool more = (li + 1 < DEPTH);
            rowpass((const GAS float*)(ws + WS_TMP), out, out + (size_t)MP * DM, out, AIN(I_POSTFFN) + li * DM, more ? AIN(I_PREMIX) + (li + 1) * DM : nullptr, more ? XN : nullptr, gw, NGW, lane);
            if (more) GRID_BAR();
        }
    }
#undef IN
}

extern "C" void kernel_launch(void* const* d_in, const int* in_sizes, int n_in, void* d_out, int out_size, void* d_ws, size_t ws_size, hipStream_t stream) {
    static int grid = 0;
    if (grid == 0) {
        if (n_in != 24 || (size_t)out_size != O_END || ws_size < WS_END) { fprintf(stderr, "kernel_launch: unexpected shapes: n_in %d out %d (want %zu) ws %zu (want %zu)\n", n_in, out_size, (size_t)O_END, ws_size, (size_t)WS_END); grid = -1; return; }
        int dev = 0, cus = 0, per_cu = 0;
        if (hipGetDevice(&dev) != hipSuccess || hipDeviceGetAttribute(&cus, hipDeviceAttributeMultiprocessorCount, dev) != hipSuccess) { grid = -1; return; }
        if (hipFuncSetAttribute((const void*)mega_fwd, hipFuncAttributeMaxDynamicSharedMemorySize, LDS_BYTES) != hipSuccess) { fprintf(stderr, "kernel_launch: hipFuncSetAttribute failed\n"); grid = -1; return; }
        if (hipOccupancyMaxActiveBlocksPerMultiprocessor(&per_cu, (const void*)mega_fwd, NWAVES * 64, LDS_BYTES) != hipSuccess || per_cu < 1) { fprintf(stderr, "kernel_launch: occupancy query reports %d\n", per_cu); }
        (void)hipGetLastError();
        grid = cus;
    }
    if (grid < 0) return;
    if (hipMemsetAsync((char*)d_ws + WS_CTL, 0, CTL_ZERO_BYTES, stream) != hipSuccess) return;
    Args a{};
    for (int i = 0; i < 24; ++i) a.in[i] = (const float*)d_in[i];
    a.out = (float*)d_out; a.ws = (unsigned char*)d_ws;
    for (int i = 0; i < 8; ++i) a.inv_freq[i] = (float)pow(500000.0, -(double)i / 8.0);
    a.ph_lo = 0; a.ph_hi = 1000;
    hipLaunchKernelGGL(mega_fwd, dim3(grid), dim3(NWAVES * 64), LDS_BYTES, stream, a);
}
```

Before: 11.52 ms.

## Split-K decode GEMMs, bf16 GEMM outputs, templated input epilogue, and reworked attention max tracking

Adds a K-offset and leading dimension to the GEMM descriptor so the small sample-row block of the output and down projections can run as split-K into an fp32 partial buffer. The prompt rows now write bf16 instead of fp32, and the following row pass sums the split partials for sample rows. The input-projection epilogue is templated per output kind, hoists the bias loads and uses nontemporal stores for the k/v fp32 outputs. The attention step folds the running max into the MFMA accumulator init and reorders K fragment loads. Together these aim to cut memory traffic and load imbalance on the small decode GEMM tail, at the cost of extra workspace, bf16 rounding of intermediates, and more complex control flow.

New measurement: 11.27 ms. 1.02x faster.

```diff
diff --git a/kernel.hip b/kernel.hip
--- a/kernel.hip
+++ b/kernel.hip
@@ -15,8 +15,8 @@
 __host__ __device__ __forceinline__ void stage_rc(int b, int& R, int& C) { const int st = b / 1024, sb = b % 1024, swz = sb ^ (((sb >> 9) & 1) << 5); R = (st >> 1) * 16 + swz / 64; C = (st & 1) * 32 + (swz % 64) / 2; }
 __host__ __device__ __forceinline__ int perm32(int rho) { const int n = rho >> 4, i = rho & 15; return 8 * (i >> 2) + 4 * n + (i & 3); }
 
-struct Unit { int pm, pn; };
-struct Gemm { const __attribute__((address_space(1))) bf16_t* A; const __attribute__((address_space(1))) bf16_t* Bt; int M, N, K; };
+struct Unit { int pm, pn, ko; };
+struct Gemm { const __attribute__((address_space(1))) bf16_t* A; const __attribute__((address_space(1))) bf16_t* Bt; int M, N, K, ld; };
 
 struct StaticOrder {
     int nM, nN, nwg, G, c;
@@ -25,7 +25,7 @@
         const long L = (long)i * G + c; if (L >= nwg) return false;
         int wgid = (int)L; { const int q = nwg / NXCD, r = nwg % NXCD, xcd = wgid % NXCD, off = wgid / NXCD; wgid = (xcd < r ? xcd * (q + 1) : r * (q + 1) + (xcd - r) * q) + off; }
         const int nig = WGM * nN, gid = wgid / nig, fm = gid * WGM, gsz = (nM - fm) < WGM ? (nM - fm) : WGM;
-        u.pm = fm + ((wgid % nig) % gsz); u.pn = (wgid % nig) / gsz; return true;
+        u.pm = fm + ((wgid % nig) % gsz); u.pn = (wgid % nig) / gsz; u.ko = 0; return true;
     }
     __device__ __forceinline__ void a_ready(const Unit&) const {}
     __device__ __forceinline__ void done(const Unit&) const {}
@@ -35,7 +35,7 @@
 template <class Epi, class Sched, bool ALIGN_EPI = false, bool SP2 = false>
 __device__ __forceinline__ void gemm_phase(PG8_LAS unsigned char* lds, const Gemm g, const Sched& S, const Epi& E) {
     const int tid = opaque_tid(), wid = __builtin_amdgcn_readfirstlane(tid >> 6), lane = tid & 63, wr = wid >> 2, wc = wid & 3, fr = lane & 15, fq = lane >> 4;
-    const int K = g.K, nt = K / BK;
+    const int K = g.ld, nt = g.K / BK;
     unsigned voffA[2], voffB[2];
 #pragma unroll
     for (int i = 0; i < 2; ++i) { int R, C; stage_rc(tid * 16 + i * 8192, R, C); const int Rb = Epi::PERM ? ((R & ~31) + perm32(R & 31)) : R;
@@ -69,7 +69,7 @@
 #pragma unroll
                 for (int n = 0; n < 2; ++n) acc[a][b][m][n] = (f32x4){0.f, 0.f, 0.f, 0.f};
     bf16x8 At[4][2], B0[2][2], B1[2][2];
-    const char* cA = (const char*)g.A + (size_t)cur.pm * tstep; const char* cB = (const char*)g.Bt + (size_t)cur.pn * tstep;
+    const char* cA = (const char*)g.A + (size_t)cur.pm * tstep + (size_t)cur.ko * 2; const char* cB = (const char*)g.Bt + (size_t)cur.pn * tstep + (size_t)cur.ko * 2;
     S.a_ready(cur);
     if constexpr (SP2) {
         PG8_STAGE(PG8_SB(0, 0), cB, voffB); PG8_STAGE(PG8_SB(0, 1), cB + hstep, voffB); PG8_STAGE(PG8_SA(0, 0), cA, voffA); PG8_STAGE(PG8_SA(0, 1), cA + hstep, voffA);
@@ -86,7 +86,7 @@
     }
     for (;;) {
         const bool has_next = S.next(ui + 1, nxt);
-        const char* nA = has_next ? (const char*)g.A + (size_t)nxt.pm * tstep : cA; const char* nB = has_next ? (const char*)g.Bt + (size_t)nxt.pn * tstep : cB;
+        const char* nA = has_next ? (const char*)g.A + (size_t)nxt.pm * tstep + (size_t)nxt.ko * 2 : cA; const char* nB = has_next ? (const char*)g.Bt + (size_t)nxt.pn * tstep + (size_t)nxt.ko * 2 : cB;
         for (int t = 0; t < nt; t += 2) {
             const bool last = (t == nt - 2);
             const char* a1 = cA + (size_t)(t + 1) * kstep;
@@ -198,7 +198,8 @@
 constexpr size_t WS_ACT = WS_UG + (size_t)MT * 5632 * 2;
 constexpr size_t WS_TMP = WS_PEND;
 constexpr size_t WS_OA = WS_TMP + 2 * UB;
-constexpr size_t WS_END = WS_OA + UB;
+constexpr size_t WS_PART = WS_OA + UB;
+constexpr size_t WS_END = WS_PART + (size_t)11 * MS * DM * 4;
 static_assert(WS_ACT + (size_t)MT * DFF * 2 <= WS_PEND, "ws overlay");
 static_assert(WS_W + 2 * W_LAYER <= WS_SLOC && WS_SLOC + 32 * MiB <= WS_XN, "ws map");
 constexpr int CW_BAR = 4096;
@@ -225,61 +226,91 @@
 struct EpiIn {
     static constexpr bool PERM = true, AFTER_DRAIN = false;
     GAS unsigned char* ws; GAS float* kout_p; GAS float* vout_p; GAS float* kout_s; GAS float* vout_s; const GAS float* rope; const GAS float* bgk;
-    __device__ __forceinline__ void operator()(const pg8::f32x4 (&acc)[2][2][4][2], const pg8::Unit& u, int wr, int wc, int fr, int fq) const {
-        const int pn = u.pn;
-        const int row0 = u.pm * 256 + wr * 64 + fr;
-        const bool sample = (u.pm >= 256);
-        GAS bf16* dst; int ldc, tcol; int kind;
-        if (pn < 4)       { dst = (GAS bf16*)(ws + WS_QA); ldc = 1024; tcol = pn * 256; kind = 0; }
-        else if (pn < 8)  { dst = (GAS bf16*)(ws + WS_KA); ldc = 1024; tcol = (pn - 4) * 256; kind = 1; }
-        else if (pn < 12) { dst = (GAS bf16*)(ws + WS_VA); ldc = 1024; tcol = (pn - 8) * 256; kind = 2; }
-        else if (pn < 14) { dst = (GAS bf16*)(ws + WS_QG); ldc = 512; tcol = (pn - 12) * 256; kind = 3; }
-        else if (pn < 16) { dst = (GAS bf16*)(ws + WS_KG); ldc = 512; tcol = (pn - 14) * 256; kind = 4; }
-        else if (pn < 20) { dst = (GAS bf16*)(ws + WS_VG); ldc = 1024; tcol = (pn - 16) * 256; kind = 4; }
-        else if (pn < 24) { dst = (GAS bf16*)(ws + WS_RG); ldc = 1024; tcol = (pn - 20) * 256; kind = 4; }
-        else if (pn < 28) { dst = (GAS bf16*)(ws + WS_GA); ldc = 1024; tcol = (pn - 24) * 256; kind = 4; }
-        else if (pn < 32) { dst = (GAS bf16*)(ws + WS_GB); ldc = 1024; tcol = (pn - 28) * 256; kind = 4; }
-        else              { dst = (GAS bf16*)(ws + WS_GK); ldc = 512; tcol = (pn - 32) * 256; kind = 5; }
+    template <int KIND>
+    __device__ __forceinline__ void run(const pg8::f32x4 (&acc)[2][2][4][2], GAS bf16* dst, int ldc, int tcol, GAS float* fout, int frow0, int row0, bool sample, int wc, int fq) const {
         const int colw = wc * 32 + 8 * fq;
-        const bool do_rope = (kind <= 1) && ((wc & 1) == 0);
+        const bool ropew = (KIND <= 1) && ((wc & 1) == 0);
+        const float sgn = (fq == 0) ? -1.f : ((fq == 1) ? 1.f : 0.f);
+        const bool rl = (fq < 2);
+        f32x4 b0 = {0.f, 0.f, 0.f, 0.f}, b1 = b0, b2 = b0, b3 = b0;
+        if (KIND == 5) { b0 = *(const GAS f32x4*)(bgk + tcol + colw); b1 = *(const GAS f32x4*)(bgk + tcol + colw + 4); b2 = *(const GAS f32x4*)(bgk + tcol + 128 + colw); b3 = *(const GAS f32x4*)(bgk + tcol + 128 + colw + 4); }
 #pragma unroll
         for (int ai = 0; ai < 2; ++ai)
 #pragma unroll
             for (int m = 0; m < 4; ++m) {
                 const int row = row0 + ai * 128 + m * 16;
-                const int pos = sample ? (PAST + (row & 15)) : (row & (SEQ - 1));
                 f32x4 cs0 = {1.f, 1.f, 1.f, 1.f}, cs1 = cs0, sn0 = {0.f, 0.f, 0.f, 0.f}, sn1 = sn0;
-                if (do_rope) { const GAS f32x4* rp = (const GAS f32x4*)(rope + (size_t)pos * 16); cs0 = rp[0]; cs1 = rp[1]; sn0 = rp[2]; sn1 = rp[3]; }
+                if (KIND <= 1) { if (ropew) {
+                    const int pos = sample ? (PAST + (row & 15)) : (row & (SEQ - 1));
+                    const GAS f32x4* rp = (const GAS f32x4*)(rope + (size_t)pos * 16);
+                    const f32x4 c0 = rp[0], c1 = rp[1], s0 = rp[2], s1 = rp[3];
+#pragma unroll
+                    for (int e = 0; e < 4; ++e) { cs0[e] = rl ? c0[e] : 1.f; cs1[e] = rl ? c1[e] : 1.f; sn0[e] = s0[e] * sgn; sn1[e] = s1[e] * sgn; }
+                } }
 #pragma unroll
                 for (int bj = 0; bj < 2; ++bj) {
                     f32x4 v0 = acc[ai][bj][m][0], v1 = acc[ai][bj][m][1];
                     const int col = tcol + bj * 128 + colw;
-                    if (do_rope) {
+                    if (KIND <= 1) { if (ropew) {
                         f32x4 o0, o1;
 #pragma unroll
                         for (int e = 0; e < 4; ++e) { o0[e] = shx<16>(v0[e]); o1[e] = shx<16>(v1[e]); }
-                        if (fq == 0) { v0 = v0 * cs0 - o0 * sn0; v1 = v1 * cs1 - o1 * sn1; }
-                        else if (fq == 1) { v0 = v0 * cs0 + o0 * sn0; v1 = v1 * cs1 + o1 * sn1; }
+                        v0 = v0 * cs0 + o0 * sn0; v1 = v1 * cs1 + o1 * sn1;
+                    } }
+                    if (KIND == 1 || KIND == 2) {
+                        GAS float* fo = fout + (size_t)(row - frow0) * 1024 + col;
+                        __builtin_nontemporal_store(v0, (GAS f32x4*)fo); __builtin_nontemporal_store(v1, (GAS f32x4*)(fo + 4));
                     }
-                    if (kind == 1 || kind == 2) {
-                        GAS float* fo = sample ? ((kind == 1 ? kout_s : vout_s) + (size_t)(row - MP) * 1024 + col)
-                                           : ((kind == 1 ? kout_p : vout_p) + (size_t)row * 1024 + col);
-                        *(GAS f32x4*)fo = v0; *(GAS f32x4*)(fo + 4) = v1;
-                    }
-                    if (kind == 0) { v0 = v0 * C2; v1 = v1 * C2; }
-                    if (kind == 3) { v0 = v0 * 0.08838834764831845f; v1 = v1 * 0.08838834764831845f; }
-                    if (kind == 5) {
-                        const f32x4 b0 = *(const GAS f32x4*)(bgk + col), b1 = *(const GAS f32x4*)(bgk + col + 4);
+                    if (KIND == 0) { v0 = v0 * C2; v1 = v1 * C2; }
+                    if (KIND == 3) { v0 = v0 * 0.08838834764831845f; v1 = v1 * 0.08838834764831845f; }
+                    if (KIND == 5) {
+                        const f32x4 ba = bj ? b2 : b0, bb = bj ? b3 : b1;
 #pragma unroll
                         for (int e = 0; e < 4; ++e) {
-                            float x = v0[e] + b0[e]; v0[e] = (fminf(x, 0.f) - __logf(1.f + __expf(-fabsf(x)))) * 0.0625f;
-                            x = v1[e] + b1[e];       v1[e] = (fminf(x, 0.f) - __logf(1.f + __expf(-fabsf(x)))) * 0.0625f;
+                            float x = v0[e] + ba[e]; v0[e] = (fminf(x, 0.f) - __logf(1.f + __expf(-fabsf(x)))) * 0.0625f;
+                            x = v1[e] + bb[e];       v1[e] = (fminf(x, 0.f) - __logf(1.f + __expf(-fabsf(x)))) * 0.0625f;
                         }
                     }
                     u32x4 w; w.x = pk2(v0[0], v0[1]); w.y = pk2(v0[2], v0[3]); w.z = pk2(v1[0], v1[1]); w.w = pk2(v1[2], v1[3]);
                     *(GAS u32x4*)(dst + (size_t)row * ldc + col) = w;
                 }
             }
+    }
+    __device__ __forceinline__ void operator()(const pg8::f32x4 (&acc)[2][2][4][2], const pg8::Unit& u, int wr, int wc, int fr, int fq) const {
+        const int pn = u.pn;
+        const int row0 = u.pm * 256 + wr * 64 + fr;
+        const bool sample = (u.pm >= 256);
+        const int frow0 = sample ? MP : 0;
+        if (pn < 4)       run<0>(acc, (GAS bf16*)(ws + WS_QA), 1024, pn * 256, nullptr, 0, row0, sample, wc, fq);
+        else if (pn < 8)  run<1>(acc, (GAS bf16*)(ws + WS_KA), 1024, (pn - 4) * 256, sample ? kout_s : kout_p, frow0, row0, sample, wc, fq);
+        else if (pn < 12) run<2>(acc, (GAS bf16*)(ws + WS_VA), 1024, (pn - 8) * 256, sample ? vout_s : vout_p, frow0, row0, sample, wc, fq);
+        else if (pn < 14) run<3>(acc, (GAS bf16*)(ws + WS_QG), 512, (pn - 12) * 256, nullptr, 0, row0, sample, wc, fq);
+        else if (pn < 16) run<4>(acc, (GAS bf16*)(ws + WS_KG), 512, (pn - 14) * 256, nullptr, 0, row0, sample, wc, fq);
+        else if (pn < 20) run<4>(acc, (GAS bf16*)(ws + WS_VG), 1024, (pn - 16) * 256, nullptr, 0, row0, sample, wc, fq);
+        else if (pn < 24) run<4>(acc, (GAS bf16*)(ws + WS_RG), 1024, (pn - 20) * 256, nullptr, 0, row0, sample, wc, fq);
+        else if (pn < 28) run<4>(acc, (GAS bf16*)(ws + WS_GA), 1024, (pn - 24) * 256, nullptr, 0, row0, sample, wc, fq);
+        else if (pn < 32) run<4>(acc, (GAS bf16*)(ws + WS_GB), 1024, (pn - 28) * 256, nullptr, 0, row0, sample, wc, fq);
+        else              run<5>(acc, (GAS bf16*)(ws + WS_GK), 512, (pn - 32) * 256, nullptr, 0, row0, sample, wc, fq);
+    }
+};
+struct SplitOrder {
+    int G, c, nks, kslice;
+    __device__ __forceinline__ bool next(int i, pg8::Unit& u) const { const int idx = i * G + c; if (idx >= 8 * nks) return false;
+        const int ks = idx % nks, r = idx / nks; u.pn = r & 3; u.pm = 256 + (r >> 2); u.ko = ks * kslice; return true; }
+    __device__ __forceinline__ void a_ready(const pg8::Unit&) const {}
+    __device__ __forceinline__ void done(const pg8::Unit&) const {}
+};
+struct EpiPart {
+    static constexpr bool PERM = true, AFTER_DRAIN = false;
+    GAS float* P; int kslice;
+    __device__ __forceinline__ void operator()(const pg8::f32x4 (&acc)[2][2][4][2], const pg8::Unit& u, int wr, int wc, int fr, int fq) const {
+        const int row0 = (u.pm - 256) * 256 + wr * 64 + fr, col0 = u.pn * 256 + wc * 32 + 8 * fq; GAS float* base = P + (size_t)(u.ko / kslice) * MS * DM;
+#pragma unroll
+        for (int ai = 0; ai < 2; ++ai)
+#pragma unroll
+            for (int m = 0; m < 4; ++m) { GAS float* rowp = base + (size_t)(row0 + ai * 128 + m * 16) * DM + col0;
+#pragma unroll
+                for (int bj = 0; bj < 2; ++bj) { *(GAS f32x4*)(rowp + bj * 128) = acc[ai][bj][m][0]; *(GAS f32x4*)(rowp + bj * 128 + 4) = acc[ai][bj][m][1]; } }
     }
 };
 struct EpiF32 {
@@ -607,31 +638,40 @@
 #define PA_VF(so, g) cat8(tr16(lds + (so) + vfo + ((g) >> 2) * 4096 + ((g) & 3) * 1024), tr16(lds + (so) + vfo + ((g) >> 2) * 4096 + ((g) & 3) * 1024 + 512))
 #define PA_SEL(P0, P1, e) (((e) < 16) ? P0[(e) & 15] : P1[(e) & 15])
 #define PA_WAITBAR(n) asm volatile("s_waitcnt vmcnt(" #n ") lgkmcnt(0)\n\ts_barrier" ::: "memory")
-#define PA_STEP(C0, C1, P0, P1, kso, vso, MASKED) do { \
+#define PA_KFJ(so, j) PA_KF(so, ((j) < 4 ? 2 * (j) : 2 * ((j) - 4) + 1))
+#define PA_STEP(C0, C1, P0, P1, kso, vso, MASKED, FIRST) do { \
         bf16x8 kf_[8]; bf16x8 vf_[16]; u32x4 pk_[4]; bool resc_ = false; \
-        kf_[0] = PA_KF(kso, 0); kf_[1] = PA_KF(kso, 1); ASBAR(); \
-        float sacc_ = P0[0] + P0[1]; \
+        kf_[0] = PA_KFJ(kso, 0); kf_[1] = PA_KFJ(kso, 1); kf_[2] = PA_KFJ(kso, 2); ASBAR(); \
+        float sacc_ = P0[0] + P0[1]; float ma_ = 0.f; \
         _Pragma("unroll") for (int j = 0; j < 8; ++j) { \
-            if (j + 2 < 8) kf_[j + 2] = PA_KF(kso, j + 2); else vf_[j - 6] = PA_VF(vso, j - 6); \
-            if (j == 0) C0 = MFMA32(kf_[j], qr[0], zero16); else if (j == 1) C1 = MFMA32(kf_[j], qr[0], zero16); \
-            else if (j & 1) C1 = MFMA32(kf_[j], qr[j >> 1], C1); else C0 = MFMA32(kf_[j], qr[j >> 1], C0); \
+            if (j + 3 < 8) kf_[j + 3] = PA_KFJ(kso, j + 3); else vf_[j - 5] = PA_VF(vso, j - 5); \
+            if (j == 0) C0 = MFMA32(kf_[0], qr[0], negm); else if (j < 4) C0 = MFMA32(kf_[j], qr[j], C0); \
+            else if (j == 4) C1 = MFMA32(kf_[4], qr[0], negm); else C1 = MFMA32(kf_[j], qr[j - 4], C1); \
             sacc_ += PA_SEL(P0, P1, 2 + 4 * j); sacc_ += PA_SEL(P0, P1, 3 + 4 * j); \
             if (j < 7) { sacc_ += PA_SEL(P0, P1, 4 + 4 * j); sacc_ += PA_SEL(P0, P1, 5 + 4 * j); } \
             APIN(sacc_); \
             pk_[j >> 1][(j & 1) * 2] = pk2(PA_SEL(P0, P1, 4 * j), PA_SEL(P0, P1, 4 * j + 1)); pk_[j >> 1][(j & 1) * 2 + 1] = pk2(PA_SEL(P0, P1, 4 * j + 2), PA_SEL(P0, P1, 4 * j + 3)); \
-            APIN(pk_[j >> 1]); ASBAR(); } \
+            APIN(pk_[j >> 1]); \
+            if (j == 4) { ma_ = max3f(C0[0], C0[1], C0[2]); ma_ = max3f(ma_, C0[3], C0[4]); APIN(ma_); } \
+            if (j == 5) { ma_ = max3f(ma_, C0[5], C0[6]); ma_ = max3f(ma_, C0[7], C0[8]); APIN(ma_); } \
+            if (j == 6) { ma_ = max3f(ma_, C0[9], C0[10]); ma_ = max3f(ma_, C0[11], C0[12]); APIN(ma_); } \
+            if (j == 7) { ma_ = max3f(ma_, C0[13], C0[14]); ma_ = fmaxf(ma_, C0[15]); APIN(ma_); } \
+            ASBAR(); } \
         lrow += sacc_; \
-        if (MASKED) { _Pragma("unroll") for (int r = 0; r < 16; ++r) { C0[r] = -1.0e30f; C1[r] = -1.0e30f; } } \
-        { float a_ = max3f(C0[0], C0[1], C1[0]), b_ = max3f(C0[2], C0[3], C1[1]); a_ = max3f(a_, C1[2], C1[3]); \
-          _Pragma("unroll") for (int r = 4; r < 16; r += 4) { a_ = max3f(a_, C0[r], C0[r + 1]); b_ = max3f(b_, C0[r + 2], C0[r + 3]); a_ = max3f(a_, C1[r], C1[r + 1]); b_ = max3f(b_, C1[r + 2], C1[r + 3]); } \
-          const float mx_ = max32x(fmaxf(a_, b_)); \
-          if (__builtin_expect(__any(mx_ > mrow + 8.f), 0)) { const float mn_ = fmaxf(mrow, mx_); const float f_ = __builtin_amdgcn_exp2f(mrow - mn_); lrow *= f_; mrow = mn_; if (hi == 0) wsf[r32] = f_; resc_ = true; } } \
+        if (MASKED) { _Pragma("unroll") for (int r = 0; r < 16; ++r) { C0[r] = -1.0e30f; C1[r] = -1.0e30f; } ma_ = -1.0e30f; } \
+        { float b_ = max3f(C1[0], C1[1], C1[2]); ma_ = max3f(ma_, C1[3], C1[4]); \
+          _Pragma("unroll") for (int r = 5; r < 13; r += 4) { b_ = max3f(b_, C1[r], C1[r + 1]); ma_ = max3f(ma_, C1[r + 2], C1[r + 3]); } \
+          b_ = max3f(b_, C1[13], C1[14]); ma_ = fmaxf(ma_, C1[15]); \
+          const float mx_ = max32x(fmaxf(ma_, b_)); \
+          if (__builtin_expect((FIRST) || __any(mx_ > 8.f), 0)) { const float dl_ = (FIRST) ? mx_ : fmaxf(mx_, 0.f); mrow += dl_; \
+              _Pragma("unroll") for (int r = 0; r < 16; ++r) { C0[r] -= dl_; C1[r] -= dl_; negm[r] = -mrow; } \
+              const float f_ = (FIRST) ? 0.f : __builtin_amdgcn_exp2f(-dl_); lrow *= f_; if (hi == 0) wsf[r32] = f_; resc_ = true; } } \
         ASBAR(); \
         _Pragma("unroll") for (int g = 0; g < 16; ++g) { \
-            if (g + 2 < 16) vf_[g + 2] = PA_VF(vso, g + 2); \
+            if (g + 3 < 16) vf_[g + 3] = PA_VF(vso, g + 3); \
             o[g >> 2] = MFMA32(__builtin_bit_cast(bf16x8, pk_[g & 3]), vf_[g], o[g >> 2]); \
-            if (g < 8) { C0[2 * g] = __builtin_amdgcn_exp2f(C0[2 * g] - mrow); C0[2 * g + 1] = __builtin_amdgcn_exp2f(C0[2 * g + 1] - mrow); APIN(C0); } \
-            else { C1[2 * g - 16] = __builtin_amdgcn_exp2f(C1[2 * g - 16] - mrow); C1[2 * g - 15] = __builtin_amdgcn_exp2f(C1[2 * g - 15] - mrow); APIN(C1); } \
+            if (g < 8) { C0[2 * g] = __builtin_amdgcn_exp2f(C0[2 * g]); C0[2 * g + 1] = __builtin_amdgcn_exp2f(C0[2 * g + 1]); APIN(C0); } \
+            else { C1[2 * g - 16] = __builtin_amdgcn_exp2f(C1[2 * g - 16]); C1[2 * g - 15] = __builtin_amdgcn_exp2f(C1[2 * g - 15]); APIN(C1); } \
             ASBAR(); } \
         if (resc_) { LDS_WAIT(); \
             _Pragma("unroll") for (int r = 0; r < 16; ++r) { const float fr_ = wsf[crow(r, hi)]; \
@@ -645,20 +685,22 @@
         _Pragma("unroll") for (int g = 0; g < 16; ++g) o[g >> 2] = MFMA32(__builtin_bit_cast(bf16x8, pk_[g & 3]), PA_VF(vso, g), o[g >> 2]); } while (0)
 #pragma unroll
     for (int r = 0; r < 16; ++r) { pB0[r] = 0.f; pB1[r] = 0.f; }
-    mrow = -1.0e30f;
+    mrow = 0.f;
+    f32x16 negm = zero16; asm volatile("" : "+v"(negm));
     PA_DMA(0); PA_DMA(1); PA_WAITBAR(4);
     for (int i = 0; i < NT; i += 2) {
         if (i + 2 < NT) PA_DMA(i + 2);
-        PA_STEP(pA0, pA1, pB0, pB1, (i & 3) * 32768, ((i == 0 ? 0 : i - 1) & 3) * 32768, false);
+        PA_STEP(pA0, pA1, pB0, pB1, (i & 3) * 32768, ((i == 0 ? 0 : i - 1) & 3) * 32768, false, (i == 0));
         if (i + 2 < NT) PA_WAITBAR(4); else PA_WAITBAR(0);
         if (i + 3 < NT) PA_DMA(i + 3);
-        PA_STEP(pB0, pB1, pA0, pA1, ((i + 1) & 3) * 32768, (i & 3) * 32768, (half == 0 && i + 2 == NT));
+        PA_STEP(pB0, pB1, pA0, pA1, ((i + 1) & 3) * 32768, (i & 3) * 32768, (half == 0 && i + 2 == NT), false);
         if (i + 3 < NT) PA_WAITBAR(4); else PA_WAITBAR(0);
     }
     PA_DRAIN(pB0, pB1, ((NT - 1) & 3) * 32768);
     __syncthreads();
 #undef PA_DMA
 #undef PA_KF
+#undef PA_KFJ
 #undef PA_VF
 #undef PA_SEL
 #undef PA_WAITBAR
@@ -890,14 +932,17 @@
             off += 8 * 256; asm volatile("" : "+v"(off)); }
 }
 
-__device__ __forceinline__ void rowpass(const GAS float* tmp, const GAS float* xin_p, const GAS float* xin_s, GAS float* xout, const GAS float* wpost, const GAS float* wnext, GAS bf16* xn, int gw, int ngw, int lane) {
+__device__ __forceinline__ void rowpass(const GAS bf16* tmp, const GAS float* part, int nks, const GAS float* xin_p, const GAS float* xin_s, GAS float* xout, const GAS float* wpost, const GAS float* wnext, GAS bf16* xn, int gw, int ngw, int lane) {
     for (int m = gw; m < MT; m += ngw) {
-        const GAS f32x4* tr = (const GAS f32x4*)(tmp + (size_t)m * DM) + lane;
+        const GAS u32x2* tr = (const GAS u32x2*)(tmp + (size_t)m * DM) + lane;
         const GAS float* xrow = (m < MP) ? xin_p + (size_t)m * DM : xin_s + (size_t)(m - MP) * DM;
         const GAS f32x4* xr = (const GAS f32x4*)xrow + lane;
         f32x4 tv[4], xv[4]; float s = 0.f;
 #pragma unroll
-        for (int j = 0; j < 4; ++j) { tv[j] = tr[64 * j]; xv[j] = xr[64 * j]; s += (tv[j].x * tv[j].x + tv[j].y * tv[j].y) + (tv[j].z * tv[j].z + tv[j].w * tv[j].w); }
+        for (int j = 0; j < 4; ++j) {
+            if (m < MP) { const u32x2 tb_ = tr[64 * j]; tv[j] = (f32x4){bflo(tb_.x), bfhi(tb_.x), bflo(tb_.y), bfhi(tb_.y)}; }
+            else { f32x4 a_ = {0.f, 0.f, 0.f, 0.f}; for (int ks = 0; ks < nks; ++ks) a_ = a_ + *((const GAS f32x4*)(part + ((size_t)ks * MS + (m - MP)) * DM) + lane + 64 * j); tv[j] = a_; }
+            xv[j] = xr[64 * j]; s += (tv[j].x * tv[j].x + tv[j].y * tv[j].y) + (tv[j].z * tv[j].z + tv[j].w * tv[j].w); }
         const float r1 = frsq(wave_sum(s) * (1.f / DM) + EPS);
         float s2 = 0.f;
 #pragma unroll
@@ -957,6 +1002,19 @@
         else if ((m0 & (SEQ - 1)) == SEQ - 16) { const int b = m0 >> 13; GAS float* co = cout_p + (size_t)b * 2 * DFF + c;
 #pragma unroll
             for (int e = 0; e < 8; ++e) { co[e] = gm2[e]; co[DFF + e] = gm1[e]; } }
+    }
+}
+
+__device__ __forceinline__ void kv_out_rows(const GAS bf16* KA, const GAS bf16* VA, GAS float* kp, GAS float* vp, GAS float* ks, GAS float* vs, int r0, int r1, int wave, int lane) {
+    for (int m = r0 + wave; m < r1; m += NWAVES) {
+        const GAS u32x4* kr = (const GAS u32x4*)(KA + (size_t)m * DM) + 2 * lane; const GAS u32x4* vr = (const GAS u32x4*)(VA + (size_t)m * DM) + 2 * lane;
+        const u32x4 k0 = kr[0], k1 = kr[1], v0 = vr[0], v1 = vr[1];
+        GAS f32x4* ko = (GAS f32x4*)((m < MP ? kp + (size_t)m * DM : ks + (size_t)(m - MP) * DM)) + 4 * lane;
+        GAS f32x4* vo = (GAS f32x4*)((m < MP ? vp + (size_t)m * DM : vs + (size_t)(m - MP) * DM)) + 4 * lane;
+        __builtin_nontemporal_store(((f32x4){bflo(k0.x), bfhi(k0.x), bflo(k0.y), bfhi(k0.y)}), ko);     __builtin_nontemporal_store(((f32x4){bflo(k0.z), bfhi(k0.z), bflo(k0.w), bfhi(k0.w)}), ko + 1);
+        __builtin_nontemporal_store(((f32x4){bflo(k1.x), bfhi(k1.x), bflo(k1.y), bfhi(k1.y)}), ko + 2); __builtin_nontemporal_store(((f32x4){bflo(k1.z), bfhi(k1.z), bflo(k1.w), bfhi(k1.w)}), ko + 3);
+        __builtin_nontemporal_store(((f32x4){bflo(v0.x), bfhi(v0.x), bflo(v0.y), bfhi(v0.y)}), vo);     __builtin_nontemporal_store(((f32x4){bflo(v0.z), bfhi(v0.z), bflo(v0.w), bfhi(v0.w)}), vo + 1);
+        __builtin_nontemporal_store(((f32x4){bflo(v1.x), bfhi(v1.x), bflo(v1.y), bfhi(v1.y)}), vo + 2); __builtin_nontemporal_store(((f32x4){bflo(v1.z), bfhi(v1.z), bflo(v1.w), bfhi(v1.w)}), vo + 3);
     }
 }
 
@@ -1021,7 +1079,7 @@
         const int pb = 1 + li * 16;
         if (EN(1) && IN(pb + 0)) { OPQ(); GAS unsigned char* wl = ws + WS_W + (size_t)li * W_LAYER; GAS bf16* const XN = (GAS bf16*)(ws + WS_XN); const GAS float* rope = (const GAS float*)(ws + WS_ROPE);
           for (int rep = 0; rep < ((REP(1) && li == 0) ? 2 : 1); ++rep) {
-            pg8::Gemm g{(const GAS pg8::bf16_t*)XN, (const GAS pg8::bf16_t*)(wl + W_IN), MT, NIN, DM}; pg8::StaticOrder S; S.init(MT, NIN, G, bx);
+            pg8::Gemm g{(const GAS pg8::bf16_t*)XN, (const GAS pg8::bf16_t*)(wl + W_IN), MT, NIN, DM, DM}; pg8::StaticOrder S; S.init(MT, NIN, G, bx);
             EpiIn E{ws, out + O_KP + (size_t)li * MP * DM, out + O_VP + (size_t)li * MP * DM, out + O_KS + (size_t)li * MS * DM, out + O_VS + (size_t)li * MS * DM, rope, AIN(I_BGK2) + li * 512};
             pg8::gemm_phase<EpiIn, pg8::StaticOrder, true, true>(lds, g, S, E);
             GRID_BAR();
@@ -1100,22 +1158,25 @@
         }
         if (EN(4) && IN(pb + 3)) { OPQ(); GAS unsigned char* wl = ws + WS_W + (size_t)li * W_LAYER; GAS bf16* const XN = (GAS bf16*)(ws + WS_XN); const GAS float* rope = (const GAS float*)(ws + WS_ROPE);
           for (int rep = 0; rep < ((REP(4) && li == 0) ? 2 : 1); ++rep) {
-            pg8::Gemm g{(const GAS pg8::bf16_t*)(ws + WS_QA), (const GAS pg8::bf16_t*)(wl + W_O), MT, DM, DM}; pg8::StaticOrder S; S.init(MT, DM, G, bx);
-            EpiF32 E{(GAS float*)(ws + WS_TMP), DM};
-            pg8::gemm_phase<EpiF32, pg8::StaticOrder, true, true>(lds, g, S, E);
+            pg8::Gemm g{(const GAS pg8::bf16_t*)(ws + WS_QA), (const GAS pg8::bf16_t*)(wl + W_O), MP, DM, DM, DM}; pg8::StaticOrder S; S.init(MP, DM, G, bx);
+            EpiB16 E{(GAS bf16*)(ws + WS_TMP), DM};
+            pg8::gemm_phase<EpiB16, pg8::StaticOrder, true, true>(lds, g, S, E);
+            { pg8::Gemm g2{(const GAS pg8::bf16_t*)(ws + WS_QA), (const GAS pg8::bf16_t*)(wl + W_O), MT, DM, 256, DM}; SplitOrder S2{G, bx, DM / 256, 256};
+              EpiPart E2{(GAS float*)(ws + WS_PART), 256};
+              pg8::gemm_phase<EpiPart, SplitOrder, true, true>(lds, g2, S2, E2); }
             GRID_BAR();
           }
         }
         if (EN(5) && IN(pb + 4)) { OPQ(); GAS unsigned char* wl = ws + WS_W + (size_t)li * W_LAYER; GAS bf16* const XN = (GAS bf16*)(ws + WS_XN); const GAS float* rope = (const GAS float*)(ws + WS_ROPE);
           for (int rep = 0; rep < ((REP(5) && li == 0) ? 2 : 1); ++rep) {
-            rowpass((const GAS float*)(ws + WS_TMP), li == 0 ? AIN(I_XP) : out, li == 0 ? AIN(I_XS) : out + (size_t)MP * DM, out,
+            rowpass((const GAS bf16*)(ws + WS_TMP), (const GAS float*)(ws + WS_PART), DM / 256, li == 0 ? AIN(I_XP) : out, li == 0 ? AIN(I_XS) : out + (size_t)MP * DM, out,
                     AIN(I_POSTMIX) + li * DM, AIN(I_PREFFN) + li * DM, XN, gw, NGW, lane);
             GRID_BAR();
           }
         }
         if (EN(6) && IN(pb + 5)) { OPQ(); GAS unsigned char* wl = ws + WS_W + (size_t)li * W_LAYER; GAS bf16* const XN = (GAS bf16*)(ws + WS_XN); const GAS float* rope = (const GAS float*)(ws + WS_ROPE);
           for (int rep = 0; rep < ((REP(6) && li == 0) ? 2 : 1); ++rep) {
-            pg8::Gemm g{(const GAS pg8::bf16_t*)XN, (const GAS pg8::bf16_t*)(wl + W_UP), MT, 2 * DFF, DM}; pg8::StaticOrder S; S.init(MT, 2 * DFF, G, bx);
+            pg8::Gemm g{(const GAS pg8::bf16_t*)XN, (const GAS pg8::bf16_t*)(wl + W_UP), MT, 2 * DFF, DM, DM}; pg8::StaticOrder S; S.init(MT, 2 * DFF, G, bx);
             EpiB16 E{(GAS bf16*)(ws + WS_UG), 2 * DFF};
             pg8::gemm_phase<EpiB16, pg8::StaticOrder, true, true>(lds, g, S, E);
             GRID_BAR();
@@ -1130,15 +1191,18 @@
         }
         if (EN(8) && IN(pb + 7)) { OPQ(); GAS unsigned char* wl = ws + WS_W + (size_t)li * W_LAYER; GAS bf16* const XN = (GAS bf16*)(ws + WS_XN); const GAS float* rope = (const GAS float*)(ws + WS_ROPE);
           for (int rep = 0; rep < ((REP(8) && li == 0) ? 2 : 1); ++rep) {
-            pg8::Gemm g{(const GAS pg8::bf16_t*)(ws + WS_ACT), (const GAS pg8::bf16_t*)(wl + W_DN), MT, DM, DFF}; pg8::StaticOrder S; S.init(MT, DM, G, bx);
-            EpiF32 E{(GAS float*)(ws + WS_TMP), DM};
-            pg8::gemm_phase<EpiF32, pg8::StaticOrder, true, true>(lds, g, S, E);
+            pg8::Gemm g{(const GAS pg8::bf16_t*)(ws + WS_ACT), (const GAS pg8::bf16_t*)(wl + W_DN), MP, DM, DFF, DFF}; pg8::StaticOrder S; S.init(MP, DM, G, bx);
+            EpiB16 E{(GAS bf16*)(ws + WS_TMP), DM};
+            pg8::gemm_phase<EpiB16, pg8::StaticOrder, true, true>(lds, g, S, E);
+            { pg8::Gemm g2{(const GAS pg8::bf16_t*)(ws + WS_ACT), (const GAS pg8::bf16_t*)(wl + W_DN), MT, DM, 256, DFF}; SplitOrder S2{G, bx, DFF / 256, 256};
+              EpiPart E2{(GAS float*)(ws + WS_PART), 256};
+              pg8::gemm_phase<EpiPart, SplitOrder, true, true>(lds, g2, S2, E2); }
             GRID_BAR();
           }
         }
         if (EN(9) && IN(pb + 8)) { OPQ(); GAS unsigned char* wl = ws + WS_W + (size_t)li * W_LAYER; GAS bf16* const XN = (GAS bf16*)(ws + WS_XN); const GAS float* rope = (const GAS float*)(ws + WS_ROPE);
             const bool more = (li + 1 < DEPTH);
-            rowpass((const GAS float*)(ws + WS_TMP), out, out + (size_t)MP * DM, out, AIN(I_POSTFFN) + li * DM, more ? AIN(I_PREMIX) + (li + 1) * DM : nullptr, more ? XN : nullptr, gw, NGW, lane);
+            rowpass((const GAS bf16*)(ws + WS_TMP), (const GAS float*)(ws + WS_PART), DFF / 256, out, out + (size_t)MP * DM, out, AIN(I_POSTFFN) + li * DM, more ? AIN(I_PREMIX) + (li + 1) * DM : nullptr, more ? XN : nullptr, gw, NGW, lane);
             if (more) GRID_BAR();
         }
     }
```
